# Performance work log

Measured on AMD Instinct MI355X. Metric: run time of the kernel, lower is better.

The kernel has to match this reference:

```python
"""Interleaved hybrid decoder trunk: 4 pre-norm residual layers over one shared residual stream.

Layer i uses token mixer (i mod 3): 0 = sliding-window GQA with attention sinks and a
shared T5 relative-position bias, 1 = short gated convolution (LFM2 style), 2 = causal
multi-scale pooling mixer (PoolFormer style). Every layer is followed by a dense SwiGLU FFN.
16 learned meta tokens are prepended before layer 0 and dropped after the final RMSNorm.

Inputs:  x (BATCH, SEQ, D_MODEL) float32 plus parameters (see setup_inputs).
Output:  (BATCH, SEQ, D_MODEL).
"""
import math
import jax, jax.numpy as jnp
from jax import lax

D_MODEL = 1024
BATCH = 2
SEQ = 8192
DEPTH = 4

N_MIXERS = 3
N_META = 16
RMS_EPS = 1e-6
N_HEADS = 16
N_KV_HEADS = 4
HEAD_DIM = 64
GROUP = N_HEADS // N_KV_HEADS
WINDOW = 128
BLOCK = 128
N_BUCKETS = 32
MAX_DISTANCE = 128
CONV_WIDTH = 3
POOL_WINDOWS = (2, 4, 8, 16)
N_POOL_GROUPS = len(POOL_WINDOWS)
POOL_GROUP_DIM = D_MODEL // N_POOL_GROUPS
D_FF = ((8 * D_MODEL + 3 * 256 - 1) // (3 * 256)) * 256
N_ATTN = len(range(0, DEPTH, N_MIXERS))
N_CONV = len(range(1, DEPTH, N_MIXERS))
N_POOL = len(range(2, DEPTH, N_MIXERS))


def rms_norm(x, g):
    xf = x.astype(jnp.float32)
    y = xf * lax.rsqrt(jnp.mean(xf * xf, axis=-1, keepdims=True) + RMS_EPS)
    return (y * g.astype(jnp.float32)).astype(x.dtype)


def rel_bucket(dist):
    """T5 unidirectional bucket of a causal distance (query_pos - key_pos >= 0)."""
    max_exact = N_BUCKETS // 2
    d = jnp.maximum(dist, 0)
    df = jnp.maximum(d, 1).astype(jnp.float32)
    large = max_exact + (jnp.log(df / max_exact) / math.log(MAX_DISTANCE / max_exact)
                         * (N_BUCKETS - max_exact)).astype(jnp.int32)
    large = jnp.minimum(large, N_BUCKETS - 1)
    return jnp.where(d < max_exact, d, large)


def rel_bias(rel_table, dist):
    """dist (...,) int -> bias (H, ...) float32."""
    b = rel_table.astype(jnp.float32)[rel_bucket(dist)]
    return jnp.moveaxis(b, -1, 0)


def sliding_window_attention(h, w_qkv, b_qkv, w_o, b_o, sinks, rel_table):
    """h (B, N_META + S, D). Real queries see all meta keys plus a causal window of 128 real keys."""
    bsz, L, _ = h.shape
    S = L - N_META
    nb = S // BLOCK
    qkv = h @ w_qkv + b_qkv
    q, k, v = jnp.split(qkv, [N_HEADS * HEAD_DIM, (N_HEADS + N_KV_HEADS) * HEAD_DIM], axis=-1)
    q = q.reshape(bsz, L, N_KV_HEADS, GROUP, HEAD_DIM) * (HEAD_DIM ** -0.5)
    k = k.reshape(bsz, L, N_KV_HEADS, HEAD_DIM)
    v = v.reshape(bsz, L, N_KV_HEADS, HEAD_DIM)
    qm, qr = q[:, :N_META], q[:, N_META:]
    km, kr = k[:, :N_META], k[:, N_META:]
    vm, vr = v[:, :N_META], v[:, N_META:]
    sink = sinks.astype(jnp.float32).reshape(N_KV_HEADS, GROUP)

    im = jnp.arange(N_META)
    dist_mm = im[:, None] - im[None, :]
    s_mm = jnp.einsum('bqkgd,bmkd->bkgqm', qm, km).astype(jnp.float32)
    s_mm = s_mm + rel_bias(rel_table, dist_mm).reshape(N_KV_HEADS, GROUP, N_META, N_META)
    s_mm = jnp.where(dist_mm >= 0, s_mm, -jnp.inf)
    sink_mm = jnp.broadcast_to(sink[None, :, :, None, None], s_mm.shape[:-1] + (1,))
    p_mm = jax.nn.softmax(jnp.concatenate([s_mm, sink_mm], axis=-1), axis=-1)[..., :N_META]
    o_m = jnp.einsum('bkgqm,bmkd->bqkgd', p_mm.astype(v.dtype), vm)
    o_m = o_m.reshape(bsz, N_META, N_HEADS * HEAD_DIM)

    qb = qr.reshape(bsz, nb, BLOCK, N_KV_HEADS, GROUP, HEAD_DIM)
    kb = jnp.pad(kr, ((0, 0), (BLOCK, 0), (0, 0), (0, 0))).reshape(bsz, nb + 1, BLOCK, N_KV_HEADS, HEAD_DIM)
    vb = jnp.pad(vr, ((0, 0), (BLOCK, 0), (0, 0), (0, 0))).reshape(bsz, nb + 1, BLOCK, N_KV_HEADS, HEAD_DIM)
    k_band = jnp.concatenate([kb[:, :-1], kb[:, 1:]], axis=2)
    v_band = jnp.concatenate([vb[:, :-1], vb[:, 1:]], axis=2)

    iq = jnp.arange(BLOCK)[:, None]
    jk = jnp.arange(2 * BLOCK)[None, :]
    dist_band = BLOCK + iq - jk
    blk = jnp.arange(nb)[:, None, None]
    valid = (dist_band >= 0) & (dist_band < WINDOW) & ((blk > 0) | (jk >= BLOCK))
    bias_band = rel_bias(rel_table, dist_band).reshape(N_KV_HEADS, GROUP, BLOCK, 2 * BLOCK)

    qpos = N_META + jnp.arange(nb)[:, None] * BLOCK + jnp.arange(BLOCK)[None, :]
    dist_meta = qpos[:, :, None] - im[None, None, :]
    bias_meta = jnp.moveaxis(rel_bias(rel_table, dist_meta), 0, 1)
    bias_meta = bias_meta.reshape(nb, N_KV_HEADS, GROUP, BLOCK, N_META)

    s_band = jnp.einsum('bnqkgd,bnskd->bnkgqs', qb, k_band).astype(jnp.float32) + bias_band
    s_band = jnp.where(valid[None, :, None, None], s_band, -jnp.inf)
    s_meta = jnp.einsum('bnqkgd,bmkd->bnkgqm', qb, km).astype(jnp.float32) + bias_meta[None]
    sink_b = jnp.broadcast_to(sink[None, None, :, :, None, None], s_band.shape[:-1] + (1,))
    p = jax.nn.softmax(jnp.concatenate([s_meta, s_band, sink_b], axis=-1), axis=-1)
    p_meta = p[..., :N_META].astype(v.dtype)
    p_band = p[..., N_META:N_META + 2 * BLOCK].astype(v.dtype)
    o_r = (jnp.einsum('bnkgqm,bmkd->bnqkgd', p_meta, vm)
           + jnp.einsum('bnkgqs,bnskd->bnqkgd', p_band, v_band))
    o_r = o_r.reshape(bsz, S, N_HEADS * HEAD_DIM)

    o = jnp.concatenate([o_m, o_r], axis=1)
    return o @ w_o + b_o


def short_conv_mixer(h, w_in, conv_w, w_out):
    """y = W_out( B * conv_w3( C * u ) ), [B, C, u] = W_in h; causal depthwise width-3 conv."""
    L = h.shape[1]
    gate_b, gate_c, u = jnp.split(h @ w_in, 3, axis=-1)
    z = gate_c * u
    zp = jnp.pad(z, ((0, 0), (CONV_WIDTH - 1, 0), (0, 0)))
    conv = sum(conv_w[t] * zp[:, t:t + L] for t in range(CONV_WIDTH))
    return (gate_b * conv) @ w_out


def pooling_mixer(h, w_pool, scale):
    """Four channel groups: trailing mean over 2/4/8/16 positions minus the token, per-group linear, per-channel scale."""
    bsz, L, D = h.shape
    hf = h.astype(jnp.float32).reshape(bsz, L, N_POOL_GROUPS, POOL_GROUP_DIM)
    cs = jnp.pad(lax.cumsum(hf, axis=1), ((0, 0), (1, 0), (0, 0), (0, 0)))
    t = jnp.arange(L)[:, None]
    win = jnp.array(POOL_WINDOWS, dtype=jnp.int32)[None, :]
    lo = jnp.maximum(t + 1 - win, 0)
    count = jnp.minimum(win, t + 1).astype(jnp.float32)
    lower = cs[:, lo, jnp.arange(N_POOL_GROUPS)[None, :], :]
    mix = (cs[:, 1:] - lower) / count[None, :, :, None] - hf
    out = jnp.einsum('blgc,gcd->blgd', mix.astype(h.dtype), w_pool).reshape(bsz, L, D)
    return out * scale


def swiglu(h, w_gate, w_up, w_down):
    return (jax.nn.silu(h @ w_gate) * (h @ w_up)) @ w_down


def setup_inputs(seed: int = 0) -> dict:
    key = jax.random.key(seed)
    ks = jax.random.split(key, 20)
    f32 = jnp.float32
    qkv_out = (N_HEADS + 2 * N_KV_HEADS) * HEAD_DIM
    nrm = lambda k, shape, s: jax.random.normal(k, shape, f32) * s
    return {
        "x": nrm(ks[0], (BATCH, SEQ, D_MODEL), 1.0),
        "meta_tokens": nrm(ks[1], (N_META, D_MODEL), 1.0),
        "rel_bias_table": nrm(ks[2], (N_BUCKETS, N_HEADS), 0.5),
        "norm_mix": 1.0 + nrm(ks[3], (DEPTH, D_MODEL), 0.02),
        "norm_ffn": 1.0 + nrm(ks[4], (DEPTH, D_MODEL), 0.02),
        "norm_final": 1.0 + nrm(ks[5], (D_MODEL,), 0.02),
        "attn_w_qkv": nrm(ks[6], (N_ATTN, D_MODEL, qkv_out), D_MODEL ** -0.5),
        "attn_b_qkv": nrm(ks[7], (N_ATTN, qkv_out), 0.02),
        "attn_w_o": nrm(ks[8], (N_ATTN, N_HEADS * HEAD_DIM, D_MODEL), (N_HEADS * HEAD_DIM) ** -0.5),
        "attn_b_o": nrm(ks[9], (N_ATTN, D_MODEL), 0.02),
        "attn_sinks": nrm(ks[10], (N_ATTN, N_HEADS), 1.0),
        "conv_w_in": nrm(ks[11], (N_CONV, D_MODEL, 3 * D_MODEL), D_MODEL ** -0.5),
        "conv_w": nrm(ks[12], (N_CONV, CONV_WIDTH, D_MODEL), CONV_WIDTH ** -0.5),
        "conv_w_out": nrm(ks[13], (N_CONV, D_MODEL, D_MODEL), D_MODEL ** -0.5),
        "pool_w": nrm(ks[14], (N_POOL, N_POOL_GROUPS, POOL_GROUP_DIM, POOL_GROUP_DIM), POOL_GROUP_DIM ** -0.5),
        "pool_scale": 1.0 + nrm(ks[15], (N_POOL, D_MODEL), 0.1),
        "ffn_w_gate": nrm(ks[16], (DEPTH, D_MODEL, D_FF), D_MODEL ** -0.5),
        "ffn_w_up": nrm(ks[17], (DEPTH, D_MODEL, D_FF), D_MODEL ** -0.5),
        "ffn_w_down": nrm(ks[18], (DEPTH, D_FF, D_MODEL), D_FF ** -0.5),
    }


def reference(x, meta_tokens, rel_bias_table, norm_mix, norm_ffn, norm_final,
              attn_w_qkv, attn_b_qkv, attn_w_o, attn_b_o, attn_sinks,
              conv_w_in, conv_w, conv_w_out,
              pool_w, pool_scale,
              ffn_w_gate, ffn_w_up, ffn_w_down):
    bsz = x.shape[0]
    meta = jnp.broadcast_to(meta_tokens.astype(x.dtype)[None], (bsz, N_META, D_MODEL))
    h = jnp.concatenate([meta, x], axis=1)
    for i in range(DEPTH):
        kind, j = i % N_MIXERS, i // N_MIXERS
        a = rms_norm(h, norm_mix[i])
        if kind == 0:
            m = sliding_window_attention(a, attn_w_qkv[j], attn_b_qkv[j], attn_w_o[j], attn_b_o[j],
                                         attn_sinks[j], rel_bias_table)
        elif kind == 1:
            m = short_conv_mixer(a, conv_w_in[j], conv_w[j], conv_w_out[j])
        else:
            m = pooling_mixer(a, pool_w[j], pool_scale[j])
        h = h + m.astype(h.dtype)
        h = h + swiglu(rms_norm(h, norm_ffn[i]), ffn_w_gate[i], ffn_w_up[i], ffn_w_down[i])
    h = rms_norm(h, norm_final)
    return h[:, N_META:]
```

## Files before the change

kernel.hip:

```cpp
#include <hip/hip_runtime.h>
#include <cstdio>
#include <cstdint>

#ifndef MK_N_LAUNCHES
#define MK_N_LAUNCHES 1
#endif
#ifndef PROBE_MASK
#define PROBE_MASK 0u
#endif
#ifndef PROBE_XBAR
#define PROBE_XBAR 0
#endif

#define LAS __attribute__((address_space(3)))
#define GAS __attribute__((address_space(1)))
typedef unsigned short bf16_t;
typedef short bf16x8 __attribute__((ext_vector_type(8)));
typedef short s16x4 __attribute__((ext_vector_type(4)));
typedef float f32x2 __attribute__((ext_vector_type(2)));
typedef float f32x4 __attribute__((ext_vector_type(4)));
typedef float f32x16 __attribute__((ext_vector_type(16)));
typedef unsigned u32x2 __attribute__((ext_vector_type(2)));
typedef unsigned u32x4 __attribute__((ext_vector_type(4)));
typedef __bf16 bf16x2_t __attribute__((ext_vector_type(2)));

constexpr int D = 1024, NB = 2, S = 8192, NMETA = 16, LSEQ = S + NMETA;
constexpr int MR = NB * S;
constexpr int MT = MR + NMETA;
constexpr int MP = 65 * 256;
constexpr int NH = 16, NKV = 4, HD = 64, NQKV = 1536, FF = 2816;
constexpr float EPS = 1e-6f;
constexpr float LOG2E = 1.4426950408889634f;
constexpr float QSCALE = 0.125f * LOG2E;
constexpr int NWAVES = 8, NTHR = 512;

constexpr size_t MiB = 1u << 20;
constexpr size_t WS_CTL = 0, CTL_ZERO_BYTES = 1 * MiB;
constexpr size_t WS_HMETA = 1 * MiB;
constexpr size_t WS_SSQ = 2 * MiB;
constexpr size_t WS_SSQM = 3 * MiB + 512 * 1024;
constexpr size_t WS_TB = 4 * MiB;
constexpr size_t WS_W = 5 * MiB;
constexpr size_t W_QKV = 0, W_O = 3 * MiB, W_ATT_STRIDE = 5 * MiB;
constexpr size_t W_CIN = 10 * MiB, W_COUT = 16 * MiB, W_POOL = 18 * MiB;
constexpr size_t W_FFN = 19 * MiB, W_FFN_STRIDE = 33 * MiB / 2, W_GU = 0, W_DN = 11 * MiB;
constexpr size_t WS_HB = 90 * MiB;
constexpr size_t WS_BIG = 123 * MiB;
constexpr size_t BIG_QKV = 0, BIG_O = 49 * MiB;
constexpr size_t BIG_GB = 0, BIG_Z = 33 * MiB, BIG_G = 66 * MiB;
constexpr size_t WS_END = 256 * MiB;
static_assert(W_FFN + 4 * W_FFN_STRIDE <= 85 * MiB && WS_W + 85 * MiB <= WS_HB, "weights");
static_assert(WS_HB + (size_t)MP * D * 2 <= WS_BIG && WS_BIG + (size_t)MP * FF * 2 <= WS_END, "ws map");

constexpr int CW_BAR = 4096;

constexpr int RING_BYTES = 131072;
constexpr int LDSCTL_OFF = RING_BYTES, MISC_OFF = LDSCTL_OFF + 320;
constexpr int LDS_BYTES = 147456;

__device__ __forceinline__ unsigned cvtpk(float lo, float hi) { f32x2 v = {lo, hi}; bf16x2_t b = __builtin_convertvector(v, bf16x2_t); return __builtin_bit_cast(unsigned, b); }
__device__ __forceinline__ float bf2f(unsigned short u) { return __builtin_bit_cast(float, (unsigned)u << 16); }
__device__ __forceinline__ float wave_sum(float v) {
#pragma unroll
    for (int o = 1; o < 64; o <<= 1) v += __shfl_xor(v, o);
    return v;
}
__device__ __forceinline__ int rowof(int b, int t) { return t < NMETA ? MR + t : b * S + (t - NMETA); }
__device__ __forceinline__ int bucket_of(int dist) {
    if (dist < 16) return dist < 0 ? 0 : dist;
    int v = 16 + (int)(log2f((float)dist * 0.0625f) * (16.0f / 3.0f));
    return v > 31 ? 31 : v;
}
#define LDS_WAIT() asm volatile("s_waitcnt lgkmcnt(0)" ::: "memory")
#define VM_WAIT() asm volatile("s_waitcnt vmcnt(0)" ::: "memory")

namespace pg8 {
constexpr int BM = 256, BK = 64, HALF = 128, HTB = HALF * BK * 2, STAGE_BYTES = 8 * HTB, NXCD = 8, WGM = 8;
__host__ __device__ __forceinline__ int lds_byte(int r, int c) { const int st = (r >> 4) * 2 + (c >> 5), rr = r & 15, cc = c & 31, ob = rr * 64 + cc * 2; return st * 1024 + (ob ^ (((ob >> 9) & 1) << 5)); }
__host__ __device__ __forceinline__ void stage_rc(int b, int& R, int& C) { const int st = b / 1024, sb = b % 1024, swz = sb ^ (((sb >> 9) & 1) << 5); R = (st >> 1) * 16 + swz / 64; C = (st & 1) * 32 + (swz % 64) / 2; }
__host__ __device__ __forceinline__ int perm32(int rho) { const int n = rho >> 4, i = rho & 15; return 8 * (i >> 2) + 4 * n + (i & 3); }

struct Unit { int pm, pn; };
struct Gemm { const bf16_t* A; const bf16_t* Bt; int lda, ldb, K, a_pn_off; };

struct StaticOrder {
    int nM, nN, nwg, G, c;
    __device__ void init(int nM_, int nN_, int G_, int c_) { nM = nM_; nN = nN_; nwg = nM * nN; G = G_; c = c_; }
    __device__ bool next(int i, Unit& u) const {
        const long L = (long)i * G + c; if (L >= nwg) return false;
        int wgid = (int)L; { const int q = nwg / NXCD, r = nwg % NXCD, xcd = wgid % NXCD, off = wgid / NXCD; wgid = (xcd < r ? xcd * (q + 1) : r * (q + 1) + (xcd - r) * q) + off; }
        const int nig = WGM * nN, gid = wgid / nig, fm = gid * WGM, gsz = (nM - fm) < WGM ? (nM - fm) : WGM;
        u.pm = fm + ((wgid % nig) % gsz); u.pn = (wgid % nig) / gsz; return true;
    }
};

__device__ __forceinline__ float rstd_of(const float* ssq, int row) {
    const f32x4* p = (const f32x4*)(ssq + (size_t)row * 16);
    const f32x4 a = p[0], b = p[1], c = p[2], d = p[3];
    const float s = ((a[0] + a[1]) + (a[2] + a[3])) + ((b[0] + b[1]) + (b[2] + b[3])) + ((c[0] + c[1]) + (c[2] + c[3])) + ((d[0] + d[1]) + (d[2] + d[3]));
    return __builtin_amdgcn_rsqf(s * (1.0f / D) + EPS);
}

struct EpiQKV {
    static constexpr bool PERM = true;
    bf16_t* O; const float* bias; const float* ssq;
    __device__ __forceinline__ void operator()(const f32x4 (&acc)[2][2][4][2], const Unit& u, int wr, int wc, int fr, int fq) const {
        const int row0 = u.pm * BM + wr * 64 + fr, col0 = u.pn * BM + wc * 32 + 8 * fq;
        const float sc = u.pn < 4 ? QSCALE : 1.0f;
        f32x4 bv[2][2];
#pragma unroll
        for (int bj = 0; bj < 2; ++bj)
#pragma unroll
            for (int n = 0; n < 2; ++n) bv[bj][n] = *(const f32x4*)(bias + col0 + bj * HALF + 4 * n);
#pragma unroll
        for (int ai = 0; ai < 2; ++ai)
#pragma unroll
            for (int m = 0; m < 4; ++m) {
                const int row = row0 + ai * HALF + m * 16; const float rs = rstd_of(ssq, row);
                bf16_t* rowp = O + (size_t)row * NQKV + col0;
#pragma unroll
                for (int bj = 0; bj < 2; ++bj) {
                    const f32x4 v0 = (acc[ai][bj][m][0] * rs + bv[bj][0]) * sc, v1 = (acc[ai][bj][m][1] * rs + bv[bj][1]) * sc;
                    u32x4 w; w.x = cvtpk(v0[0], v0[1]); w.y = cvtpk(v0[2], v0[3]); w.z = cvtpk(v1[0], v1[1]); w.w = cvtpk(v1[2], v1[3]);
                    *(u32x4*)(rowp + bj * HALF) = w;
                }
            }
    }
};
__device__ __forceinline__ float silu_mul(float g, float u) { return g * __builtin_amdgcn_rcpf(1.0f + __builtin_amdgcn_exp2f(-g * LOG2E)) * u; }
struct EpiSwiGLU {
    static constexpr bool PERM = true;
    bf16_t* O; const float* ssq;
    __device__ __forceinline__ void operator()(const f32x4 (&acc)[2][2][4][2], const Unit& u, int wr, int wc, int fr, int fq) const {
        const int row0 = u.pm * BM + wr * 64 + fr, col0 = u.pn * HALF + wc * 32 + 8 * fq;
#pragma unroll
        for (int ai = 0; ai < 2; ++ai)
#pragma unroll
            for (int m = 0; m < 4; ++m) {
                const int row = row0 + ai * HALF + m * 16; const float rs = rstd_of(ssq, row);
                const f32x4 g0 = acc[ai][0][m][0] * rs, g1 = acc[ai][0][m][1] * rs, u0 = acc[ai][1][m][0] * rs, u1 = acc[ai][1][m][1] * rs;
                u32x4 w; w.x = cvtpk(silu_mul(g0[0], u0[0]), silu_mul(g0[1], u0[1])); w.y = cvtpk(silu_mul(g0[2], u0[2]), silu_mul(g0[3], u0[3]));
                w.z = cvtpk(silu_mul(g1[0], u1[0]), silu_mul(g1[1], u1[1])); w.w = cvtpk(silu_mul(g1[2], u1[2]), silu_mul(g1[3], u1[3]));
                *(u32x4*)(O + (size_t)row * FF + col0) = w;
            }
    }
};
struct EpiConvIn {
    static constexpr bool PERM = true;
    bf16_t* GB; bf16_t* Z; const float* ssq;
    __device__ __forceinline__ void operator()(const f32x4 (&acc)[2][2][4][2], const Unit& u, int wr, int wc, int fr, int fq) const {
        const int row0 = u.pm * BM + wr * 64 + fr;
        if (u.pn < 4) {
            const int col0 = u.pn * BM + wc * 32 + 8 * fq;
#pragma unroll
            for (int ai = 0; ai < 2; ++ai)
#pragma unroll
                for (int m = 0; m < 4; ++m) {
                    const int row = row0 + ai * HALF + m * 16; const float rs = rstd_of(ssq, row);
                    bf16_t* rowp = GB + (size_t)row * D + col0;
#pragma unroll
                    for (int bj = 0; bj < 2; ++bj) {
                        const f32x4 v0 = acc[ai][bj][m][0] * rs, v1 = acc[ai][bj][m][1] * rs;
                        u32x4 w; w.x = cvtpk(v0[0], v0[1]); w.y = cvtpk(v0[2], v0[3]); w.z = cvtpk(v1[0], v1[1]); w.w = cvtpk(v1[2], v1[3]);
                        *(u32x4*)(rowp + bj * HALF) = w;
                    }
                }
        } else {
            const int col0 = (u.pn - 4) * HALF + wc * 32 + 8 * fq;
#pragma unroll
            for (int ai = 0; ai < 2; ++ai)
#pragma unroll
                for (int m = 0; m < 4; ++m) {
                    const int row = row0 + ai * HALF + m * 16; const float rs = rstd_of(ssq, row); const float r2 = rs * rs;
                    const f32x4 z0 = acc[ai][0][m][0] * acc[ai][1][m][0] * r2, z1 = acc[ai][0][m][1] * acc[ai][1][m][1] * r2;
                    u32x4 w; w.x = cvtpk(z0[0], z0[1]); w.y = cvtpk(z0[2], z0[3]); w.z = cvtpk(z1[0], z1[1]); w.w = cvtpk(z1[2], z1[3]);
                    *(u32x4*)(Z + (size_t)row * D + col0) = w;
                }
        }
    }
};
struct EpiResid {
    static constexpr bool PERM = false;
    const bf16_t* HBi; bf16_t* HBo; float* fout; float* ssq; const float* bias; const float* cscale; int rmask;
    __device__ __forceinline__ void operator()(const f32x4 (&acc)[2][2][4][2], const Unit& u, int wr, int wc, int fr, int fq) const {
        const int col0 = u.pn * BM + wc * 32 + 4 * fq;
        f32x4 bv[2][2], cs[2][2];
#pragma unroll
        for (int bj = 0; bj < 2; ++bj)
#pragma unroll
            for (int n = 0; n < 2; ++n) {
                bv[bj][n] = bias ? *(const f32x4*)(bias + col0 + bj * HALF + n * 16) : (f32x4){0.f, 0.f, 0.f, 0.f};
                cs[bj][n] = cscale ? *(const f32x4*)(cscale + col0 + bj * HALF + n * 16) : (f32x4){1.f, 1.f, 1.f, 1.f};
            }
        const size_t off0 = (size_t)(u.pm * BM + wr * 64 + fr) * D + col0;
        u32x2 cur[2][2], nxt[2][2];
#pragma unroll
        for (int bj = 0; bj < 2; ++bj)
#pragma unroll
            for (int n = 0; n < 2; ++n) cur[bj][n] = *(const u32x2*)(HBi + off0 + bj * HALF + n * 16);
#pragma unroll
        for (int gi = 0; gi < 8; ++gi) {
            const int ai = gi >> 2, m = gi & 3;
            if (gi < 7) { const size_t offn = off0 + (size_t)(((gi + 1) >> 2) * HALF + ((gi + 1) & 3) * 16) * D;
#pragma unroll
                for (int bj = 0; bj < 2; ++bj)
#pragma unroll
                    for (int n = 0; n < 2; ++n) nxt[bj][n] = *(const u32x2*)(HBi + offn + bj * HALF + n * 16); }
            const int srow = (u.pm * BM + ai * HALF + wr * 64 + m * 16 + fr) & rmask; const size_t soff = (size_t)srow * D + col0;
            float q = 0.f;
#pragma unroll
            for (int bj = 0; bj < 2; ++bj)
#pragma unroll
                for (int n = 0; n < 2; ++n) {
                    const u32x2 hb = cur[bj][n];
                    const f32x4 h4 = (f32x4){__builtin_bit_cast(float, hb.x << 16), __builtin_bit_cast(float, hb.x & 0xffff0000u), __builtin_bit_cast(float, hb.y << 16), __builtin_bit_cast(float, hb.y & 0xffff0000u)};
                    const f32x4 v = h4 + (acc[ai][bj][m][n] + bv[bj][n]) * cs[bj][n];
                    if (fout) *(f32x4*)(fout + soff + bj * HALF + n * 16) = v;
                    u32x2 w; w.x = cvtpk(v[0], v[1]); w.y = cvtpk(v[2], v[3]);
                    *(u32x2*)(HBo + soff + bj * HALF + n * 16) = w;
                    q += (v[0] * v[0] + v[1] * v[1]) + (v[2] * v[2] + v[3] * v[3]);
                }
            q += __shfl_xor(q, 16); q += __shfl_xor(q, 32);
            if (fq == 0) ssq[(size_t)srow * 16 + u.pn * 4 + wc] = q;
#pragma unroll
            for (int bj = 0; bj < 2; ++bj)
#pragma unroll
                for (int n = 0; n < 2; ++n) cur[bj][n] = nxt[bj][n];
        }
    }
};

template <class Epi>
__device__ __forceinline__ void gemm_phase(LAS unsigned char* lds, const Gemm g, const StaticOrder& S, const Epi& E, const int tid) {
    const int wid = __builtin_amdgcn_readfirstlane(tid >> 6), lane = tid & 63, wr = wid >> 2, wc = wid & 3, fr = lane & 15, fq = lane >> 4;
    const int K = g.K, nt = K / BK;
    unsigned voffA[2], voffB[2];
#pragma unroll
    for (int i = 0; i < 2; ++i) { int R, C; stage_rc(tid * 16 + i * 8192, R, C); const int Rb = Epi::PERM ? ((R & ~31) + perm32(R & 31)) : R;
        voffA[i] = (unsigned)(R * g.lda + C) * 2u; voffB[i] = (unsigned)(Rb * g.ldb + C) * 2u; }
    const size_t kstep = (size_t)(BK * 2);
    const size_t hstepA = (size_t)HALF * g.lda * 2, hstepB = (size_t)HALF * g.ldb * 2;
    const size_t tstepA = 2 * hstepA, tstepB = 2 * hstepB;
    const size_t pnoffA = (size_t)g.a_pn_off * 2;
    const unsigned ldsw = (unsigned)wid * 1024u;
    const int aoff = lds_byte(wr * 64 + fr, fq * 8), boff = lds_byte(wc * 32 + fr, fq * 8);
#define PG8_SA(b, h) (((b) * 2 + (h)) * HTB)
#define PG8_SB(b, h) ((4 + (b) * 2 + (h)) * HTB)
#define PG8_STAGE(bufoff, gbase, voff) do { _Pragma("unroll") for (int _i = 0; _i < 2; ++_i) \
        __builtin_amdgcn_global_load_lds((const unsigned*)((const char*)(gbase) + (voff)[_i]), (LAS unsigned*)(lds + (bufoff) + ldsw + _i * 8192), 16, 0, 0); } while (0)
#define PG8_LDA(dst, b, h) do { _Pragma("unroll") for (int m = 0; m < 4; ++m) _Pragma("unroll") for (int k = 0; k < 2; ++k) dst[m][k] = *(const LAS bf16x8*)(lds + PG8_SA(b, h) + aoff + m * 2048 + k * 1024); } while (0)
#define PG8_LDB(dst, b, h) do { _Pragma("unroll") for (int n = 0; n < 2; ++n) _Pragma("unroll") for (int k = 0; k < 2; ++k) dst[n][k] = *(const LAS bf16x8*)(lds + PG8_SB(b, h) + boff + n * 2048 + k * 1024); } while (0)
#define PG8_MMA(ai, bj, At, Bt) do { __builtin_amdgcn_s_setprio(1); _Pragma("unroll") for (int m = 0; m < 4; ++m) _Pragma("unroll") for (int n = 0; n < 2; ++n) _Pragma("unroll") for (int k = 0; k < 2; ++k) \
        acc[ai][bj][m][n] = __builtin_amdgcn_mfma_f32_16x16x32_bf16(Bt[n][k], At[m][k], acc[ai][bj][m][n], 0, 0, 0); __builtin_amdgcn_s_setprio(0); } while (0)
#define PG8_WAIT_V(n) asm volatile("s_waitcnt vmcnt(" #n ")" ::: "memory")
#define PG8_WAIT_L(n) asm volatile("s_waitcnt lgkmcnt(" #n ")" ::: "memory")
#define PG8_BAR __builtin_amdgcn_s_barrier()
#define PG8_SCHED __builtin_amdgcn_sched_barrier(0)
    Unit cur, nxt; int ui = 0;
    if (!S.next(0, cur)) return;
    f32x4 acc[2][2][4][2];
#pragma unroll
    for (int a = 0; a < 2; ++a)
#pragma unroll
        for (int b = 0; b < 2; ++b)
#pragma unroll
            for (int m = 0; m < 4; ++m)
#pragma unroll
                for (int n = 0; n < 2; ++n) acc[a][b][m][n] = (f32x4){0.f, 0.f, 0.f, 0.f};
    bf16x8 At[4][2], B0[2][2], B1[2][2];
    const char* cA = (const char*)g.A + (size_t)cur.pm * tstepA + (size_t)cur.pn * pnoffA; const char* cB = (const char*)g.Bt + (size_t)cur.pn * tstepB;
    PG8_STAGE(PG8_SB(0, 0), cB, voffB); PG8_STAGE(PG8_SB(0, 1), cB + hstepB, voffB); PG8_STAGE(PG8_SA(0, 0), cA, voffA); PG8_STAGE(PG8_SA(0, 1), cA + hstepA, voffA);
    if (wr == 1) PG8_BAR;
    PG8_WAIT_V(2); PG8_BAR;
    PG8_STAGE(PG8_SB(1, 0), cB + kstep, voffB); PG8_STAGE(PG8_SA(1, 0), cA + kstep, voffA); PG8_STAGE(PG8_SB(1, 1), cB + hstepB + kstep, voffB);
    PG8_WAIT_V(6); PG8_BAR;
    for (;;) {
        const bool has_next = S.next(ui + 1, nxt);
        const char* nA = has_next ? (const char*)g.A + (size_t)nxt.pm * tstepA + (size_t)nxt.pn * pnoffA : cA; const char* nB = has_next ? (const char*)g.Bt + (size_t)nxt.pn * tstepB : cB;
        for (int t = 0; t < nt; t += 2) {
            const bool last = (t == nt - 2);
            const char* a1 = cA + (size_t)(t + 1) * kstep;
            const char* a2 = last ? nA : cA + (size_t)(t + 2) * kstep; const char* b2 = last ? nB : cB + (size_t)(t + 2) * kstep;
            const char* a3 = a2 + kstep; const char* b3 = b2 + kstep;
            PG8_LDB(B0, 0, 0); PG8_LDB(B1, 0, 1); PG8_SCHED; PG8_LDA(At, 0, 0); PG8_STAGE(PG8_SA(1, 1), a1 + hstepA, voffA);
            PG8_WAIT_V(8); PG8_WAIT_L(0); PG8_BAR; PG8_MMA(0, 0, At, B0); PG8_MMA(0, 1, At, B1); PG8_BAR; PG8_SCHED;
            PG8_LDA(At, 0, 1); PG8_STAGE(PG8_SB(0, 0), b2, voffB); PG8_STAGE(PG8_SB(0, 1), b2 + hstepB, voffB); PG8_STAGE(PG8_SA(0, 0), a2, voffA);
            PG8_WAIT_V(8); PG8_WAIT_L(0); PG8_BAR; PG8_MMA(1, 0, At, B0); PG8_MMA(1, 1, At, B1); PG8_BAR; PG8_SCHED;
            PG8_LDB(B0, 1, 0); PG8_LDB(B1, 1, 1); PG8_SCHED; PG8_LDA(At, 1, 0); PG8_STAGE(PG8_SA(0, 1), a2 + hstepA, voffA);
            PG8_WAIT_V(8); PG8_WAIT_L(0); PG8_BAR; PG8_MMA(0, 0, At, B0); PG8_MMA(0, 1, At, B1); PG8_BAR; PG8_SCHED;
            PG8_LDA(At, 1, 1); PG8_STAGE(PG8_SB(1, 0), b3, voffB); PG8_STAGE(PG8_SB(1, 1), b3 + hstepB, voffB); PG8_STAGE(PG8_SA(1, 0), a3, voffA);
            PG8_WAIT_V(8); PG8_WAIT_L(0); PG8_BAR; PG8_MMA(1, 0, At, B0); PG8_MMA(1, 1, At, B1); PG8_BAR; PG8_SCHED;
        }
        if (wr == 0) PG8_BAR;
        E(acc, cur, wr, wc, fr, fq);
        if (!has_next) break;
#pragma unroll
        for (int a = 0; a < 2; ++a)
#pragma unroll
            for (int b = 0; b < 2; ++b)
#pragma unroll
                for (int m = 0; m < 4; ++m)
#pragma unroll
                    for (int n = 0; n < 2; ++n) acc[a][b][m][n] = (f32x4){0.f, 0.f, 0.f, 0.f};
        cur = nxt; cA = nA; cB = nB; ++ui;
        if (wr == 1) PG8_BAR;
    }
    PG8_WAIT_V(0);
    PG8_BAR;
#undef PG8_SA
#undef PG8_SB
#undef PG8_STAGE
#undef PG8_LDA
#undef PG8_LDB
#undef PG8_MMA
#undef PG8_WAIT_V
#undef PG8_WAIT_L
#undef PG8_BAR
#undef PG8_SCHED
}
}

namespace att {
constexpr int R = 288;
constexpr int K_OFF = 0, K_BYTES = 8 * R * 16, V_OFF = K_BYTES, V_BYTES = 2 * R * 64, TB_OFF = V_OFF + V_BYTES, TOTAL = TB_OFF + 4 * 256 * 4;
static_assert(TOTAL <= RING_BYTES, "attention LDS");
__device__ __forceinline__ s16x4 vtr(const LAS unsigned char* p) { return __builtin_amdgcn_ds_read_tr16_b64_v4i16((LAS s16x4*)p); }

template <int NT, bool META>
__device__ __forceinline__ void group(const LAS unsigned char* lds, const bf16_t* qkv, bf16_t* o, float sink2, int b, int kvh, int nblk, int g, int qs, int lane) {
    const int q = lane & 31, hi = lane >> 5, hq = 4 * kvh + g;
    int row; if (META) row = MR + (q < NMETA ? q : NMETA - 1); else row = b * S + nblk * 128 + 32 * qs + q;
    bf16x8 qf[4];
#pragma unroll
    for (int ds = 0; ds < 4; ++ds) qf[ds] = *(const bf16x8*)(qkv + (size_t)row * NQKV + hq * 64 + 16 * ds + 8 * hi);
    f32x16 sc[NT];
#pragma unroll
    for (int ti = 0; ti < NT; ++ti) {
        const int rb = ti == 0 ? 0 : 32 * (qs + ti);
        f32x16 a = {};
#pragma unroll
        for (int ds = 0; ds < 4; ++ds) { const bf16x8 kf = *(const LAS bf16x8*)(lds + K_OFF + (2 * ds + hi) * (R * 16) + (rb + q) * 16); a = __builtin_amdgcn_mfma_f32_32x32x16_bf16(kf, qf[ds], a, 0, 0, 0); }
        sc[ti] = a;
    }
    const LAS float* tb = (const LAS float*)(lds + TB_OFF) + g * 256;
    float mx = sink2;
    int base[16];
#pragma unroll
    for (int r = 0; r < 16; ++r) base[r] = (r & 3) + 8 * (r >> 2) + 4 * hi - q;
#pragma unroll
    for (int ti = 0; ti < NT; ++ti) {
        if (ti == 0) {
#pragma unroll
            for (int r = 0; r < 16; ++r) {
                float v = -1e30f;
                if (r < 8) {
                    const int kk = (r & 3) + 8 * (r >> 2) + 4 * hi;
                    if (META) { v = kk <= q ? sc[0][r] + tb[(q - kk) & 255] : -1e30f; }
                    else { int dist = NMETA + nblk * 128 + 32 * qs + q - kk; dist = dist > 255 ? 255 : dist; v = sc[0][r] + tb[dist]; }
                }
                sc[0][r] = v; mx = fmaxf(mx, v);
            }
        } else {
            const bool tile_ok = nblk > 0 || qs + ti - 1 >= 4;
#pragma unroll
            for (int r = 0; r < 16; ++r) {
                const float bias = tb[128 - 32 * (ti - 1) - base[r]];
                bool valid = tile_ok;
                if (ti == 1) valid = valid && base[r] >= 1;
                if (ti == 5) valid = valid && base[r] <= 0;
                const float v = valid ? sc[ti][r] + bias : -1e30f; sc[ti][r] = v; mx = fmaxf(mx, v);
            }
        }
    }
    mx = fmaxf(mx, __shfl_xor(mx, 32));
    float ls = 0.f;
#pragma unroll
    for (int ti = 0; ti < NT; ++ti)
#pragma unroll
        for (int r = 0; r < 16; ++r) { const float p = __builtin_amdgcn_exp2f(sc[ti][r] - mx); sc[ti][r] = p; ls += p; }
    ls += __shfl_xor(ls, 32); ls += __builtin_amdgcn_exp2f(sink2 - mx);
    f32x16 oT[2]; oT[0] = f32x16{}; oT[1] = f32x16{};
#pragma unroll
    for (int ti = 0; ti < NT; ++ti) {
        const int rb = ti == 0 ? 0 : 32 * (qs + ti);
#pragma unroll
        for (int s = 0; s < 2; ++s) {
            u32x4 pw; pw.x = cvtpk(sc[ti][8 * s + 0], sc[ti][8 * s + 1]); pw.y = cvtpk(sc[ti][8 * s + 2], sc[ti][8 * s + 3]); pw.z = cvtpk(sc[ti][8 * s + 4], sc[ti][8 * s + 5]); pw.w = cvtpk(sc[ti][8 * s + 6], sc[ti][8 * s + 7]);
            const bf16x8 pf = __builtin_bit_cast(bf16x8, pw);
#pragma unroll
            for (int dt = 0; dt < 2; ++dt) {
                const LAS unsigned char* vp = lds + V_OFF + dt * (R * 64) + (rb + 16 * s + 4 * hi + ((lane & 15) >> 2)) * 64 + ((lane >> 4) & 1) * 32 + (lane & 3) * 8;
                const s16x4 lo = vtr(vp), h4 = vtr(vp + 512);
                const bf16x8 vf = (bf16x8){lo[0], lo[1], lo[2], lo[3], h4[0], h4[1], h4[2], h4[3]};
                oT[dt] = __builtin_amdgcn_mfma_f32_32x32x16_bf16(vf, pf, oT[dt], 0, 0, 0);
            }
        }
    }
    const float inv = 1.0f / ls;
    if (!META || q < NMETA) {
#pragma unroll
        for (int dt = 0; dt < 2; ++dt)
#pragma unroll
            for (int rg = 0; rg < 4; ++rg) {
                u32x2 w; w.x = cvtpk(oT[dt][4 * rg + 0] * inv, oT[dt][4 * rg + 1] * inv); w.y = cvtpk(oT[dt][4 * rg + 2] * inv, oT[dt][4 * rg + 3] * inv);
                *(u32x2*)(o + (size_t)row * D + hq * 64 + 32 * dt + 8 * rg + 4 * hi) = w;
            }
    }
}

__device__ __forceinline__ void unit(LAS unsigned char* lds, const bf16_t* qkv, bf16_t* o, const float* TBg, const float* sinks, int b, int kvh, int nblk, int tid) {
    asm volatile("" : "+v"(tid));
    const int lane = tid & 63, wid = __builtin_amdgcn_readfirstlane(tid >> 6);
#pragma unroll
    for (int i = 0; i < 9; ++i) {
        const int task = tid + NTHR * i, isv = task >= 8 * R ? 1 : 0, rem = task - isv * 8 * R, row = rem >> 3, ch = rem & 7;
        int grow = -1;
        if (row < 32) { if (row < NMETA) grow = MR + row; }
        else { const int jk = row - 32; if (nblk < 64 && (nblk > 0 || jk >= 128)) grow = b * S + (nblk - 1) * 128 + jk; }
        u32x4 v = (u32x4){0u, 0u, 0u, 0u};
        if (grow >= 0) v = *(const u32x4*)(qkv + (size_t)grow * NQKV + 1024 + isv * 256 + kvh * 64 + ch * 8);
        const int dst = isv ? V_OFF + (ch >> 2) * (R * 64) + row * 64 + (ch & 3) * 16 : K_OFF + ch * (R * 16) + row * 16;
        *(LAS u32x4*)(lds + dst) = v;
    }
    { LAS float* tb = (LAS float*)(lds + TB_OFF); tb[tid] = TBg[(size_t)(4 * kvh) * 256 + tid]; tb[tid + 512] = TBg[(size_t)(4 * kvh) * 256 + tid + 512]; }
    __syncthreads();
    const int g = wid >> 1;
    const float sink2 = sinks[4 * kvh + g] * LOG2E;
    if (nblk < 64) {
#pragma unroll 1
        for (int i = 0; i < 2; ++i) group<6, false>(lds, qkv, o, sink2, b, kvh, nblk, g, 2 * (wid & 1) + i, lane);
    } else if ((wid & 1) == 0) {
        group<1, true>(lds, qkv, o, sink2, b, kvh, nblk, g, 0, lane);
    }
    __syncthreads();
}
}

namespace meta {
__device__ __forceinline__ bf16_t tobf(float v) { return (bf16_t)(cvtpk(v, 0.f) & 0xffffu); }
__device__ __forceinline__ void rstd4(const float* ssqm, int lane, float (&rs)[4]) {
    const f32x4* p = (const f32x4*)(ssqm + (lane & 15) * 64 + (lane >> 4) * 16);
    const f32x4 a = p[0], b = p[1], c = p[2], d = p[3];
    float s = ((a[0] + a[1]) + (a[2] + a[3])) + ((b[0] + b[1]) + (b[2] + b[3])) + ((c[0] + c[1]) + (c[2] + c[3])) + ((d[0] + d[1]) + (d[2] + d[3]));
    s += __shfl_xor(s, 16); s += __shfl_xor(s, 32);
    const float r = __builtin_amdgcn_rsqf(s * (1.0f / D) + EPS);
#pragma unroll
    for (int reg = 0; reg < 4; ++reg) rs[reg] = __shfl(r, 4 * (lane >> 4) + reg);
}
template <int NBF>
__device__ __forceinline__ void mma16(const bf16_t* A, int lda, const bf16_t* B0, const bf16_t* B1, int ldb, int K, f32x4& c0, f32x4& c1, int lane) {
    const int r = lane & 15, kq = lane >> 4;
    const bf16_t* ap = A + (size_t)r * lda + 8 * kq; const bf16_t* bp0 = B0 + (size_t)r * ldb + 8 * kq; const bf16_t* bp1 = B1 + (size_t)r * ldb + 8 * kq;
    for (int k = 0; k < K; k += 256) {
        bf16x8 a[8], b0[8], b1[8];
#pragma unroll
        for (int u = 0; u < 8; ++u) { a[u] = *(const bf16x8*)(ap + k + 32 * u); b0[u] = *(const bf16x8*)(bp0 + k + 32 * u); if (NBF == 2) b1[u] = *(const bf16x8*)(bp1 + k + 32 * u); }
#pragma unroll
        for (int u = 0; u < 8; ++u) { c0 = __builtin_amdgcn_mfma_f32_16x16x32_bf16(a[u], b0[u], c0, 0, 0, 0); if (NBF == 2) c1 = __builtin_amdgcn_mfma_f32_16x16x32_bf16(a[u], b1[u], c1, 0, 0, 0); }
    }
}
__device__ __forceinline__ void task_qkv(int task, const bf16_t* HB, const bf16_t* Wt, const float* bias, const float* ssqm, bf16_t* qkv, int lane) {
    const int n0 = 16 * task; f32x4 c0 = {0.f, 0.f, 0.f, 0.f}, c1 = c0;
    mma16<1>(HB + (size_t)MR * D, D, Wt + (size_t)n0 * D, Wt, D, D, c0, c1, lane);
    float rs[4]; rstd4(ssqm, lane, rs);
    const int n = n0 + (lane & 15); const float bv = bias[n], sc = n0 < 1024 ? QSCALE : 1.0f;
#pragma unroll
    for (int reg = 0; reg < 4; ++reg) { const int row = 4 * (lane >> 4) + reg; qkv[(size_t)(MR + row) * NQKV + n] = tobf((c0[reg] * rs[reg] + bv) * sc); }
}
__device__ __forceinline__ void task_gu(int task, const bf16_t* HB, const bf16_t* Wgu, const float* ssqm, bf16_t* act, int lane) {
    const int c = 16 * task; f32x4 c0 = {0.f, 0.f, 0.f, 0.f}, c1 = c0;
    const bf16_t* B0 = Wgu + (size_t)(256 * (c >> 7) + (c & 127)) * D;
    mma16<2>(HB + (size_t)MR * D, D, B0, B0 + (size_t)128 * D, D, D, c0, c1, lane);
    float rs[4]; rstd4(ssqm, lane, rs);
#pragma unroll
    for (int reg = 0; reg < 4; ++reg) { const int row = 4 * (lane >> 4) + reg; act[(size_t)(MR + row) * FF + c + (lane & 15)] = tobf(pg8::silu_mul(c0[reg] * rs[reg], c1[reg] * rs[reg])); }
}
__device__ __forceinline__ void task_cin(int task, const bf16_t* HB, const bf16_t* Wcin, const float* ssqm, bf16_t* GB, bf16_t* Z, int lane) {
    f32x4 c0 = {0.f, 0.f, 0.f, 0.f}, c1 = c0; float rs[4];
    if (task < 64) {
        const int n0 = 16 * task;
        mma16<1>(HB + (size_t)MR * D, D, Wcin + (size_t)n0 * D, Wcin, D, D, c0, c1, lane);
        rstd4(ssqm, lane, rs);
#pragma unroll
        for (int reg = 0; reg < 4; ++reg) { const int row = 4 * (lane >> 4) + reg; GB[(size_t)(MR + row) * D + n0 + (lane & 15)] = tobf(c0[reg] * rs[reg]); }
    } else {
        const int c = 16 * (task - 64);
        const bf16_t* B0 = Wcin + (size_t)(1024 + 256 * (c >> 7) + (c & 127)) * D;
        mma16<2>(HB + (size_t)MR * D, D, B0, B0 + (size_t)128 * D, D, D, c0, c1, lane);
        rstd4(ssqm, lane, rs);
#pragma unroll
        for (int reg = 0; reg < 4; ++reg) { const int row = 4 * (lane >> 4) + reg; Z[(size_t)(MR + row) * D + c + (lane & 15)] = tobf(c0[reg] * c1[reg] * rs[reg] * rs[reg]); }
    }
}
__device__ __forceinline__ void task_res(int task, const bf16_t* A, int lda, int a_pn_off, const bf16_t* Wt, int ldb, int K, const float* bias, const float* cscale, float* hmeta, bf16_t* HB, float* ssqm, int lane) {
    const int n0 = 16 * task; f32x4 c0 = {0.f, 0.f, 0.f, 0.f}, c1 = c0;
    mma16<1>(A + (size_t)MR * lda + (size_t)(n0 >> 8) * a_pn_off, lda, Wt + (size_t)n0 * ldb, Wt, ldb, K, c0, c1, lane);
    const int n = n0 + (lane & 15); const float bv = bias ? bias[n] : 0.f, cs = cscale ? cscale[n] : 1.0f;
#pragma unroll
    for (int reg = 0; reg < 4; ++reg) {
        const int row = 4 * (lane >> 4) + reg;
        const float v = hmeta[(size_t)row * D + n] + (c0[reg] + bv) * cs;
        hmeta[(size_t)row * D + n] = v; HB[(size_t)(MR + row) * D + n] = tobf(v);
        float q = v * v; q += __shfl_xor(q, 1); q += __shfl_xor(q, 2); q += __shfl_xor(q, 4); q += __shfl_xor(q, 8);
        if ((lane & 15) == 0) ssqm[row * 64 + task] = q;
    }
}
}

#define XB_TMO      128
#define XB_XCNT(j)  (256  + 64 * (j))
#define XB_XSUB(j)  (1280 + 64 * (j))
#define XB_XGEN(j)  (2304 + 64 * (j))
#define XB_TOP      3328
#define XB_TOPGEN   3392
#define XCD_BAR_WORDS 3456
#define XB_SPIN_CAP (1u << 18)
__device__ __forceinline__ unsigned xb_ld(unsigned* p)              { return __hip_atomic_load(p, __ATOMIC_RELAXED, __HIP_MEMORY_SCOPE_AGENT); }
__device__ __forceinline__ unsigned xb_add(unsigned* p, unsigned v) { return __hip_atomic_fetch_add(p, v, __ATOMIC_RELAXED, __HIP_MEMORY_SCOPE_AGENT); }
__device__ __forceinline__ unsigned xb_xcc_id() { return (unsigned)__builtin_amdgcn_s_getreg((3 << 11) | 20) & 0xFu; }
#define XB_SPIN(cond, bar) do { unsigned _sp = 0; while (cond) { __builtin_amdgcn_s_sleep(1); \
    if ((++_sp & 255u) == 0u) { if (xb_ld(&(bar)[XB_TMO])) break; if (_sp > XB_SPIN_CAP) { atomicAdd(&(bar)[XB_TMO], 1u); break; } } } } while (0)
struct XcdBarrier { unsigned* bar; unsigned x; volatile LAS unsigned* st; };
__device__ __forceinline__ XcdBarrier xcd_barrier_post(unsigned* bar, volatile LAS unsigned* st) {
    XcdBarrier b; b.bar = bar; b.x = xb_xcc_id(); b.st = st;
    if (threadIdx.x == 0) (void)xb_add(&bar[XB_XCNT(b.x)], 1u);
    return b;
}
__device__ __forceinline__ void xcd_barrier_complete(unsigned* bar, unsigned x, unsigned& nloc, unsigned& nx) {
    const unsigned G = gridDim.x * gridDim.y * gridDim.z;
    unsigned sum, cnt, mine, sp = 0u;
    for (;;) {
        sum = 0u; cnt = 0u; mine = 0u;
#pragma unroll
        for (unsigned j = 0; j < 16; ++j) { const unsigned c = xb_ld(&bar[XB_XCNT(j)]); sum += c; cnt += (c > 0u) ? 1u : 0u; mine = (j == x) ? c : mine; }
        if (sum == G) break;
        __builtin_amdgcn_s_sleep(1);
        if ((++sp & 255u) == 0u) { if (xb_ld(&bar[XB_TMO])) break; if (sp > XB_SPIN_CAP) { atomicAdd(&bar[XB_TMO], 1u); break; } }
    }
    nloc = mine > 0u ? mine : 1u; nx = cnt > 0u ? cnt : 1u;
}
__device__ __forceinline__ void xcd_barrier(const XcdBarrier& b) {
    asm volatile("s_waitcnt vmcnt(0)" ::: "memory");
    __syncthreads();
    if (threadIdx.x == 0) {
        unsigned* bar = b.bar;
        __builtin_amdgcn_s_waitcnt(0);
        unsigned nloc = b.st[0], nx = b.st[1];
        if (nloc == 0u) { xcd_barrier_complete(bar, b.x, nloc, nx); b.st[0] = nloc; b.st[1] = nx; }
        const unsigned old = xb_add(&bar[XB_XSUB(b.x)], 1u);
        const unsigned gen = old / nloc;
        if (old + 1u == (gen + 1u) * nloc) {
            __builtin_amdgcn_fence(__ATOMIC_RELEASE, "agent");
            asm volatile("s_waitcnt vmcnt(0)" ::: "memory");
            const unsigned og = xb_add(&bar[XB_TOP], 1u);
            const unsigned tg = og / nx;
            if (og + 1u == (tg + 1u) * nx) xb_add(&bar[XB_TOPGEN], 1u);
            else XB_SPIN(xb_ld(&bar[XB_TOPGEN]) == tg, bar);
            __builtin_amdgcn_fence(__ATOMIC_ACQUIRE, "agent");
            xb_add(&bar[XB_XGEN(b.x)], 1u);
            asm volatile("s_waitcnt vmcnt(0)" ::: "memory");
        } else {
            XB_SPIN(xb_ld(&bar[XB_XGEN(b.x)]) == gen, bar);
            __builtin_amdgcn_fence(__ATOMIC_ACQUIRE, "agent");
            asm volatile("s_waitcnt vmcnt(0)" ::: "memory");
        }
    }
    __syncthreads();
}

template <bool GAIN>
__device__ __forceinline__ void transpose_item(const float* W, int N, bf16_t* WT, int ldt, int k0, int n0, int drow0, const float* gain, LAS float* scr, int lane) {
    float w[32];
#pragma unroll
    for (int i = 0; i < 32; ++i) w[i] = W[(size_t)(k0 + 2 * i + (lane >> 5)) * N + n0 + (lane & 31)];
    const int c = lane & 7;
    f32x4 g0 = {1.f, 1.f, 1.f, 1.f}, g1 = g0;
    if (GAIN) { g0 = *(const f32x4*)(gain + k0 + 8 * c); g1 = *(const f32x4*)(gain + k0 + 8 * c + 4); }
#pragma unroll
    for (int i = 0; i < 32; ++i) scr[(2 * i + (lane >> 5)) * 33 + (lane & 31)] = w[i];
    LDS_WAIT(); asm volatile("" ::: "memory");
#pragma unroll
    for (int j = 0; j < 4; ++j) { const int n = (lane >> 3) + 8 * j; const LAS float* s = scr + (8 * c) * 33 + n;
        u32x4 o; o.x = cvtpk(s[0 * 33] * g0[0], s[1 * 33] * g0[1]); o.y = cvtpk(s[2 * 33] * g0[2], s[3 * 33] * g0[3]); o.z = cvtpk(s[4 * 33] * g1[0], s[5 * 33] * g1[1]); o.w = cvtpk(s[6 * 33] * g1[2], s[7 * 33] * g1[3]);
        *(u32x4*)(WT + (size_t)(drow0 + n) * ldt + k0 + 8 * c) = o; }
    LDS_WAIT(); asm volatile("" ::: "memory");
}

struct Args { const float* in[19]; float* out; unsigned char* ws; int ph_lo, ph_hi; };
constexpr int N_PHASES = 21;

__global__ void __launch_bounds__(NTHR, 2) mega_fwd(Args args) {
    extern __shared__ __attribute__((aligned(16))) unsigned char lds_raw[];
    LAS unsigned char* lds = (LAS unsigned char*)lds_raw;
    const int G = gridDim.x, bx = blockIdx.x;
    const int vcu = (G % 8 == 0) ? (bx % 8) * (G / 8) + bx / 8 : bx;
    for (int u = threadIdx.x; u < (LDS_BYTES - LDSCTL_OFF) / 4; u += NTHR) ((LAS unsigned*)(lds + LDSCTL_OFF))[u] = 0u;
    __syncthreads();
    XcdBarrier bar; bar.bar = (unsigned*)(args.ws + WS_CTL) + CW_BAR; bar.x = 0; bar.st = nullptr;
    if (MK_N_LAUNCHES == 1) bar = xcd_barrier_post((unsigned*)(args.ws + WS_CTL) + CW_BAR, (volatile LAS unsigned*)(lds + MISC_OFF) + 8);

#define IDS() int tid = threadIdx.x; asm volatile("" : "+v"(tid)); const int lane = tid & 63, wave = __builtin_amdgcn_readfirstlane(tid >> 6); \
    const int gw = vcu * NWAVES + wave, NGW = G * NWAVES, gtid = vcu * NTHR + tid, NGT = G * NTHR, mw = (G - 1 - bx) * NWAVES + wave; \
    (void)lane; (void)gw; (void)NGW; (void)gtid; (void)NGT; (void)mw

    for (int ph = args.ph_lo; ph < args.ph_hi; ++ph) {
        unsigned long long zoff = 0; asm volatile("" : "+s"(zoff));
        unsigned char* ws = args.ws + zoff;
        const float* x = args.in[0]; const float* meta_tok = args.in[1]; const float* rel_table = args.in[2];
        const float* norm_mix = args.in[3]; const float* norm_ffn = args.in[4]; const float* norm_final = args.in[5];
        const float* bqkv = args.in[7]; const float* bo = args.in[9]; const float* sinks = args.in[10];
        const float* conv_w = args.in[12]; const float* pool_scale = args.in[15];
        float* dout = args.out;
        float* hmeta = (float*)(ws + WS_HMETA); float* ssq = (float*)(ws + WS_SSQ); float* ssqm = (float*)(ws + WS_SSQM); float* TB = (float*)(ws + WS_TB);
        bf16_t* HB = (bf16_t*)(ws + WS_HB); unsigned char* wts = ws + WS_W; unsigned char* big = ws + WS_BIG;
        const int nrep = ((PROBE_MASK >> ph) & 1u) ? 2 : 1;
        for (int prep = 0; prep < nrep; ++prep) {
        const bool dry = prep + 1 < nrep;
        bf16_t* r_hb = dry ? (bf16_t*)(ws + 229 * MiB) : HB; float* r_ssq = dry ? (float*)(ws + 237 * MiB) : ssq; const int r_mask = dry ? 4095 : -1;
        float* r_fout = ph == 19 ? (dry ? (float*)(ws + 213 * MiB) : dout) : nullptr;
        if (ph == 0) {
            IDS();
            LAS float* scr = (LAS float*)(lds + wave * 16384);
            constexpr int I_ATT = 768 + 512, I_CONV = 1536 + 512, I_POOL = 128, I_FFN = 3 * 1408, NITEMS = 2 * I_ATT + I_CONV + I_POOL + 4 * I_FFN;
            for (int it = gw; it < NITEMS; it += NGW) {
                int r = it;
                if (r < 2 * I_ATT) {
                    const int j = r / I_ATT; r -= j * I_ATT; unsigned char* wl = wts + j * W_ATT_STRIDE;
                    if (r < 768) { const int kb = r / 48, nb = r % 48; transpose_item<true>(args.in[6] + (size_t)j * D * NQKV, NQKV, (bf16_t*)(wl + W_QKV), D, 64 * kb, 32 * nb, 32 * nb, norm_mix + (size_t)(3 * j) * D, scr, lane); }
                    else { r -= 768; const int kb = r / 32, nb = r % 32; transpose_item<false>(args.in[8] + (size_t)j * D * D, D, (bf16_t*)(wl + W_O), D, 64 * kb, 32 * nb, 32 * nb, nullptr, scr, lane); }
                    continue;
                }
                r -= 2 * I_ATT;
                if (r < I_CONV) {
                    if (r < 1536) { const int kb = r / 96, nb = r % 96, n0 = 32 * nb; int drow;
                        if (n0 < 1024) drow = n0; else { const int c = (n0 - 1024) & 1023, isu = n0 >= 2048 ? 1 : 0; drow = 1024 + 256 * (c >> 7) + 128 * isu + (c & 127); }
                        transpose_item<true>(args.in[11], 3 * D, (bf16_t*)(wts + W_CIN), D, 64 * kb, n0, drow, norm_mix + (size_t)1 * D, scr, lane); }
                    else { r -= 1536; const int kb = r / 32, nb = r % 32; transpose_item<false>(args.in[13], D, (bf16_t*)(wts + W_COUT), D, 64 * kb, 32 * nb, 32 * nb, nullptr, scr, lane); }
                    continue;
                }
                r -= I_CONV;
                if (r < I_POOL) { const int gi = r / 32; r -= gi * 32; const int kb = r / 8, nb = r % 8;
                    transpose_item<false>(args.in[14] + (size_t)gi * 256 * 256, 256, (bf16_t*)(wts + W_POOL), 256, 64 * kb, 32 * nb, gi * 256 + 32 * nb, nullptr, scr, lane); continue; }
                r -= I_POOL;
                { const int i = r / I_FFN; r -= i * I_FFN; unsigned char* wl = wts + W_FFN + i * W_FFN_STRIDE;
                  if (r < 2816) { const int isu = r >= 1408 ? 1 : 0; r -= isu * 1408; const int kb = r / 88, nb = r % 88, n0 = 32 * nb;
                      transpose_item<true>(args.in[16 + isu] + (size_t)i * D * FF, FF, (bf16_t*)(wl + W_GU), D, 64 * kb, n0, 256 * (n0 >> 7) + 128 * isu + (n0 & 127), norm_ffn + (size_t)i * D, scr, lane); }
                  else { r -= 2816; const int kb = r / 32, nb = r % 32; transpose_item<false>(args.in[18] + (size_t)i * FF * D, D, (bf16_t*)(wl + W_DN), FF, 64 * kb, 32 * nb, 32 * nb, nullptr, scr, lane); } }
            }
            for (int i = gtid; i < NH * 256; i += NGT) { const int h = i >> 8, dist = i & 255; TB[i] = rel_table[bucket_of(dist) * NH + h] * LOG2E; }
            for (int r0 = gw * 4; r0 < MT; r0 += NGW * 4) {
                f32x4 v[4][4];
#pragma unroll
                for (int q = 0; q < 4; ++q) { const int r = r0 + q; const float* src = r < MR ? x + (size_t)r * D : meta_tok + (size_t)(r - MR) * D; const f32x4* xr = (const f32x4*)src + lane;
#pragma unroll
                    for (int j = 0; j < 4; ++j) v[q][j] = xr[64 * j]; }
#pragma unroll
                for (int q = 0; q < 4; ++q) { const int r = r0 + q; float s = 0.f;
#pragma unroll
                    for (int j = 0; j < 4; ++j) s += (v[q][j][0] * v[q][j][0] + v[q][j][1] * v[q][j][1]) + (v[q][j][2] * v[q][j][2] + v[q][j][3] * v[q][j][3]);
                    s = wave_sum(s);
                    u32x2* o8 = (u32x2*)(HB + (size_t)r * D) + lane;
#pragma unroll
                    for (int j = 0; j < 4; ++j) { u32x2 w; w.x = cvtpk(v[q][j][0], v[q][j][1]); w.y = cvtpk(v[q][j][2], v[q][j][3]); o8[64 * j] = w; }
                    if (r >= MR) { f32x4* hm = (f32x4*)(hmeta + (size_t)(r - MR) * D) + lane;
#pragma unroll
                        for (int j = 0; j < 4; ++j) hm[64 * j] = v[q][j]; }
                    if (r < MR) { if (lane < 16) ssq[(size_t)r * 16 + lane] = lane == 0 ? s : 0.f; } else ssqm[(r - MR) * 64 + lane] = lane == 0 ? s : 0.f; }
            }
        } else if (ph == 20) {
            IDS();
            for (int r0 = gw * 4; r0 < MR; r0 += NGW * 4) {
                f32x4 v[4][4]; float p[4];
#pragma unroll
                for (int q = 0; q < 4; ++q) { const int r = r0 + q; p[q] = lane < 16 ? ssq[(size_t)r * 16 + lane] : 0.f; const f32x4* xr = (const f32x4*)(dout + (size_t)r * D) + lane;
#pragma unroll
                    for (int j = 0; j < 4; ++j) v[q][j] = xr[64 * j]; }
                const f32x4* gr = (const f32x4*)norm_final + lane; f32x4 gg[4];
#pragma unroll
                for (int j = 0; j < 4; ++j) gg[j] = gr[64 * j];
#pragma unroll
                for (int q = 0; q < 4; ++q) { const float rs = 1.0f / sqrtf(wave_sum(p[q]) * (1.0f / D) + EPS); f32x4* xr = (f32x4*)(dout + (size_t)(r0 + q) * D) + lane;
#pragma unroll
                    for (int j = 0; j < 4; ++j) xr[64 * j] = v[q][j] * rs * gg[j]; }
            }
        } else {
            const int li = ph <= 5 ? 0 : (ph <= 10 ? 1 : (ph <= 14 ? 2 : 3));
            const int first = li == 0 ? 1 : (li == 1 ? 6 : (li == 2 ? 11 : 15));
            const int last = li == 0 ? 5 : (li == 1 ? 10 : (li == 2 ? 14 : 19));
            unsigned char* wffn = wts + W_FFN + li * W_FFN_STRIDE;
            if (ph == last - 1) {
                { IDS(); pg8::Gemm g{HB, (const bf16_t*)(wffn + W_GU), D, D, D, 0}; pg8::StaticOrder So; So.init(64, 22, G, bx);
                  pg8::EpiSwiGLU E{(bf16_t*)big, ssq};
                  pg8::gemm_phase<pg8::EpiSwiGLU>(lds, g, So, E, tid); }
                { IDS(); for (int task = mw; task < 176; task += NGW) meta::task_gu(task, HB, (const bf16_t*)(wffn + W_GU), ssqm, (bf16_t*)big, lane); }
            } else if (ph == last) {
                { IDS(); pg8::Gemm g{(const bf16_t*)big, (const bf16_t*)(wffn + W_DN), FF, FF, FF, 0}; pg8::StaticOrder So; So.init(64, 4, G, bx);
                  pg8::EpiResid E{HB, r_hb, r_fout, r_ssq, nullptr, nullptr, r_mask};
                  pg8::gemm_phase<pg8::EpiResid>(lds, g, So, E, tid); }
                if (!dry) { IDS(); for (int task = mw; task < 64; task += NGW) meta::task_res(task, (const bf16_t*)big, FF, 0, (const bf16_t*)(wffn + W_DN), FF, FF, nullptr, nullptr, hmeta, HB, ssqm, lane); }
            } else if (li == 0 || li == 3) {
                const int j = li == 0 ? 0 : 1; unsigned char* wl = wts + j * W_ATT_STRIDE;
                bf16_t* qkv = (bf16_t*)(big + BIG_QKV); bf16_t* ob = (bf16_t*)(big + BIG_O);
                if (ph == first) {
                    { IDS(); pg8::Gemm g{HB, (const bf16_t*)(wl + W_QKV), D, D, D, 0}; pg8::StaticOrder So; So.init(64, 6, G, bx);
                      pg8::EpiQKV E{qkv, bqkv + (size_t)j * NQKV, ssq};
                      pg8::gemm_phase<pg8::EpiQKV>(lds, g, So, E, tid); }
                    { IDS(); for (int task = mw; task < 96; task += NGW) meta::task_qkv(task, HB, (const bf16_t*)(wl + W_QKV), bqkv + (size_t)j * NQKV, ssqm, qkv, lane); }
                } else if (ph == first + 1) {
                    for (int ui = vcu; ui < NB * NKV * 64 + NKV; ui += G) {
                        const bool mq = ui >= NB * NKV * 64; const int nblk = mq ? 64 : (ui & 63), bk = mq ? (ui - NB * NKV * 64) : (ui >> 6);
                        att::unit(lds, qkv, ob, TB, sinks + (size_t)j * NH, bk >> 2, bk & 3, nblk, threadIdx.x);
                    }
                } else {
                    { IDS(); pg8::Gemm g{ob, (const bf16_t*)(wl + W_O), D, D, D, 0}; pg8::StaticOrder So; So.init(64, 4, G, bx);
                      pg8::EpiResid E{HB, r_hb, nullptr, r_ssq, bo + (size_t)j * D, nullptr, r_mask};
                      pg8::gemm_phase<pg8::EpiResid>(lds, g, So, E, tid); }
                    if (!dry) { IDS(); for (int task = mw; task < 64; task += NGW) meta::task_res(task, ob, D, 0, (const bf16_t*)(wl + W_O), D, D, bo + (size_t)j * D, nullptr, hmeta, HB, ssqm, lane); }
                }
            } else if (li == 1) {
                bf16_t* GBb = (bf16_t*)(big + BIG_GB); bf16_t* Zb = (bf16_t*)(big + BIG_Z); bf16_t* Gb = (bf16_t*)(big + BIG_G);
                if (ph == first) {
                    { IDS(); pg8::Gemm g{HB, (const bf16_t*)(wts + W_CIN), D, D, D, 0}; pg8::StaticOrder So; So.init(64, 12, G, bx);
                      pg8::EpiConvIn E{GBb, Zb, ssq};
                      pg8::gemm_phase<pg8::EpiConvIn>(lds, g, So, E, tid); }
                    { IDS(); for (int task = mw; task < 128; task += NGW) meta::task_cin(task, HB, (const bf16_t*)(wts + W_CIN), ssqm, GBb, Zb, lane); }
                } else if (ph == first + 1) {
                    IDS();
                    for (int it = gtid; it < MT * 128; it += NGT) {
                        const int r = it >> 7, c8 = (it & 127) * 8;
                        int r1, r2;
                        if (r < MR) { const int s = r & (S - 1); r1 = s >= 1 ? r - 1 : MR + 15; r2 = s >= 2 ? r - 2 : MR + 14 + s; }
                        else { const int m = (r - MR) & 15; r1 = m >= 1 ? r - 1 : -1; r2 = m >= 2 ? r - 2 : -1; }
                        const u32x4 z0 = *(const u32x4*)(Zb + (size_t)r * D + c8);
                        u32x4 z1 = (u32x4){0u, 0u, 0u, 0u}, z2 = (u32x4){0u, 0u, 0u, 0u};
                        if (r1 >= 0) z1 = *(const u32x4*)(Zb + (size_t)r1 * D + c8);
                        if (r2 >= 0) z2 = *(const u32x4*)(Zb + (size_t)r2 * D + c8);
                        const u32x4 gb = *(const u32x4*)(GBb + (size_t)r * D + c8);
                        const float* w0 = conv_w + c8; const float* w1 = conv_w + D + c8; const float* w2 = conv_w + 2 * D + c8;
                        u32x4 ov;
#pragma unroll
                        for (int e = 0; e < 4; ++e) {
                            const unsigned a0 = z0[e], a1 = z1[e], a2 = z2[e], ag = gb[e];
                            const float lo = bf2f((unsigned short)(ag & 0xffffu)) * (w2[2 * e] * bf2f((unsigned short)(a0 & 0xffffu)) + w1[2 * e] * bf2f((unsigned short)(a1 & 0xffffu)) + w0[2 * e] * bf2f((unsigned short)(a2 & 0xffffu)));
                            const float hi = bf2f((unsigned short)(ag >> 16)) * (w2[2 * e + 1] * bf2f((unsigned short)(a0 >> 16)) + w1[2 * e + 1] * bf2f((unsigned short)(a1 >> 16)) + w0[2 * e + 1] * bf2f((unsigned short)(a2 >> 16)));
                            ov[e] = cvtpk(lo, hi);
                        }
                        *(u32x4*)(Gb + (size_t)r * D + c8) = ov;
                    }
                } else {
                    { IDS(); pg8::Gemm g{Gb, (const bf16_t*)(wts + W_COUT), D, D, D, 0}; pg8::StaticOrder So; So.init(64, 4, G, bx);
                      pg8::EpiResid E{HB, r_hb, nullptr, r_ssq, nullptr, nullptr, r_mask};
                      pg8::gemm_phase<pg8::EpiResid>(lds, g, So, E, tid); }
                    if (!dry) { IDS(); for (int task = mw; task < 64; task += NGW) meta::task_res(task, Gb, D, 0, (const bf16_t*)(wts + W_COUT), D, D, nullptr, nullptr, hmeta, HB, ssqm, lane); }
                }
            } else {
                bf16_t* MIX = (bf16_t*)big;
                if (ph == first) {
                    IDS();
                    LAS float* rsl = (LAS float*)lds;
                    const float* gmix = norm_mix + (size_t)2 * D;
                    for (int ui = vcu; ui < NB * 128 + 1; ui += G) {
                        const bool mq = ui >= NB * 128; const int b = mq ? 0 : (ui >> 7), t0 = mq ? 0 : NMETA + (ui & 127) * 64;
                        __syncthreads();
                        if (tid < 79) { const int t = t0 - 15 + tid; float rs = 0.f;
                            if (t >= 0 && t < LSEQ) { const int row = rowof(b, t); float s = 0.f;
                                if (row < MR) { const f32x4* p = (const f32x4*)(ssq + (size_t)row * 16);
#pragma unroll
                                    for (int k = 0; k < 4; ++k) { const f32x4 a = p[k]; s += (a[0] + a[1]) + (a[2] + a[3]); } }
                                else { const f32x4* p = (const f32x4*)(ssqm + (size_t)(row - MR) * 64);
#pragma unroll
                                    for (int k = 0; k < 16; ++k) { const f32x4 a = p[k]; s += (a[0] + a[1]) + (a[2] + a[3]); } }
                                rs = 1.0f / sqrtf(s * (1.0f / D) + EPS); }
                            rsl[tid] = rs; }
                        __syncthreads();
                        const int c = 2 * tid, win = 2 << (c >> 8);
                        const f32x2 gg = *(const f32x2*)(gmix + c);
#define POOL_A(t) ({ const int _t = (t); f32x2 _a = (f32x2){0.f, 0.f}; if (_t >= 0) { const int _row = rowof(b, _t); const unsigned _hb = *(const unsigned*)(HB + (size_t)_row * D + c); \
                            const f32x2 _h = (f32x2){__builtin_bit_cast(float, _hb << 16), __builtin_bit_cast(float, _hb & 0xffff0000u)}; const float _rs = rsl[_t - (t0 - 15)]; _a = _h * _rs * gg; } _a; })
                        f32x2 Ssum = (f32x2){0.f, 0.f};
                        for (int jj = 1; jj < win; ++jj) Ssum += POOL_A(t0 - jj);
                        const int tend = mq ? NMETA : t0 + 64;
                        for (int t = t0; t < tend; ++t) {
                            const f32x2 at = POOL_A(t); Ssum += at;
                            const int cnt = win < t + 1 ? win : t + 1; const float ic = 1.0f / (float)cnt;
                            const f32x2 mx = Ssum * ic - at;
                            *(unsigned*)(MIX + (size_t)rowof(b, t) * D + c) = cvtpk(mx[0], mx[1]);
                            Ssum -= POOL_A(t - win + 1);
                        }
#undef POOL_A
                    }
                    __syncthreads();
                } else {
                    { IDS(); pg8::Gemm g{MIX, (const bf16_t*)(wts + W_POOL), D, 256, 256, 256}; pg8::StaticOrder So; So.init(64, 4, G, bx);
                      pg8::EpiResid E{HB, r_hb, nullptr, r_ssq, nullptr, pool_scale, r_mask};
                      pg8::gemm_phase<pg8::EpiResid>(lds, g, So, E, tid); }
                    if (!dry) { IDS(); for (int task = mw; task < 64; task += NGW) meta::task_res(task, MIX, D, 256, (const bf16_t*)(wts + W_POOL), 256, 256, nullptr, pool_scale, hmeta, HB, ssqm, lane); }
                }
            }
        }
        if (MK_N_LAUNCHES == 1 && dry) xcd_barrier(bar);
        }
        if (MK_N_LAUNCHES == 1 && ph + 1 < args.ph_hi) { xcd_barrier(bar); for (int xb = 0; xb < PROBE_XBAR; ++xb) xcd_barrier(bar); }
    }
#undef IDS
}

extern "C" void kernel_launch(void* const* d_in, const int* in_sizes, int n_in, void* d_out, int out_size, void* d_ws, size_t ws_size, hipStream_t stream) {
    static int grid = 0;
    if (grid == 0) {
        if (n_in != 19 || out_size != MR * D || ws_size < WS_END) { fprintf(stderr, "kernel_launch: unexpected shapes (n_in %d out %d ws %zu)\n", n_in, out_size, ws_size); grid = -1; return; }
        int dev = 0, cus = 0, per_cu = 0;
        if (hipGetDevice(&dev) != hipSuccess || hipDeviceGetAttribute(&cus, hipDeviceAttributeMultiprocessorCount, dev) != hipSuccess) { grid = -1; return; }
        if (hipFuncSetAttribute((const void*)mega_fwd, hipFuncAttributeMaxDynamicSharedMemorySize, LDS_BYTES) != hipSuccess) { fprintf(stderr, "kernel_launch: hipFuncSetAttribute failed\n"); grid = -1; return; }
        if (hipOccupancyMaxActiveBlocksPerMultiprocessor(&per_cu, (const void*)mega_fwd, NTHR, LDS_BYTES) != hipSuccess || per_cu < 1) { fprintf(stderr, "kernel_launch: occupancy query says %d blocks/CU\n", per_cu); }
        (void)hipGetLastError();
        grid = cus;
    }
    if (grid < 0) return;
    if (hipMemsetAsync((char*)d_ws + WS_CTL, 0, CTL_ZERO_BYTES, stream) != hipSuccess) { fprintf(stderr, "kernel_launch: memset failed\n"); return; }
    Args a{};
    for (int i = 0; i < 19; ++i) a.in[i] = (const float*)d_in[i];
    a.out = (float*)d_out; a.ws = (unsigned char*)d_ws;
    if (MK_N_LAUNCHES == 1) {
        a.ph_lo = 0; a.ph_hi = N_PHASES;
        hipLaunchKernelGGL(mega_fwd, dim3(grid), dim3(NTHR), LDS_BYTES, stream, a);
    } else {
        for (int ph = 0; ph < N_PHASES; ++ph) { a.ph_lo = ph; a.ph_hi = ph + 1; hipLaunchKernelGGL(mega_fwd, dim3(grid), dim3(NTHR), LDS_BYTES, stream, a); }
    }
}
```

Baseline: 1.937 ms.

## Fuse pooling mix with its projection GEMM and overlap weight conversion with later phases

```diff
diff --git a/kernel.hip b/kernel.hip
--- a/kernel.hip
+++ b/kernel.hip
@@ -48,6 +48,7 @@
 constexpr size_t WS_BIG = 123 * MiB;
 constexpr size_t BIG_QKV = 0, BIG_O = 49 * MiB;
 constexpr size_t BIG_GB = 0, BIG_Z = 33 * MiB, BIG_G = 66 * MiB;
+constexpr size_t WS_HB2 = 213 * MiB;
 constexpr size_t WS_END = 256 * MiB;
 static_assert(W_FFN + 4 * W_FFN_STRIDE <= 85 * MiB && WS_W + 85 * MiB <= WS_HB, "weights");
 static_assert(WS_HB + (size_t)MP * D * 2 <= WS_BIG && WS_BIG + (size_t)MP * FF * 2 <= WS_END, "ws map");
@@ -417,8 +418,8 @@
         int grow = -1;
         if (row < 32) { if (row < NMETA) grow = MR + row; }
         else { const int jk = row - 32; if (nblk < 64 && (nblk > 0 || jk >= 128)) grow = b * S + (nblk - 1) * 128 + jk; }
-        u32x4 v = (u32x4){0u, 0u, 0u, 0u};
-        if (grow >= 0) v = *(const u32x4*)(qkv + (size_t)grow * NQKV + 1024 + isv * 256 + kvh * 64 + ch * 8);
+        u32x4 v = *(const u32x4*)(qkv + (size_t)(grow >= 0 ? grow : MR) * NQKV + 1024 + isv * 256 + kvh * 64 + ch * 8);
+        if (grow < 0) v = (u32x4){0u, 0u, 0u, 0u};
         const int dst = isv ? V_OFF + (ch >> 2) * (R * 64) + row * 64 + (ch & 3) * 16 : K_OFF + ch * (R * 16) + row * 16;
         *(LAS u32x4*)(lds + dst) = v;
     }
@@ -503,6 +504,107 @@
         hmeta[(size_t)row * D + n] = v; HB[(size_t)(MR + row) * D + n] = tobf(v);
         float q = v * v; q += __shfl_xor(q, 1); q += __shfl_xor(q, 2); q += __shfl_xor(q, 4); q += __shfl_xor(q, 8);
         if ((lane & 15) == 0) ssqm[row * 64 + task] = q;
+    }
+}
+}
+
+namespace pool {
+constexpr int RSL_OFF = MISC_OFF + 128;
+static_assert(RSL_OFF + 79 * 4 <= LDS_BYTES, "pool LDS");
+__device__ __forceinline__ int mix_off(int row, int ch  ) { return row * 2048 + ((ch ^ (row & 7)) << 4); }
+
+template <int WIN>
+__device__ __forceinline__ void mix_rows(LAS unsigned char* lds, const bf16_t* HB, const float* gmix, int b, int t0, int nrows, bool mq, int tid) {
+    const LAS float* rsl = (const LAS float*)(lds + RSL_OFF);
+    const int c = 2 * tid;
+    const f32x2 gg = *(const f32x2*)(gmix + c);
+    unsigned hv[79];
+#pragma unroll
+    for (int p = 16 - WIN; p < 79; ++p) {
+        int t = t0 - 15 + p; t = t < 0 ? 0 : (t > t0 + nrows - 1 ? t0 + nrows - 1 : t);
+        const int row = t < NMETA ? MR + t : b * S + (t - NMETA); hv[p] = *(const unsigned*)(HB + (size_t)row * D + c);
+    }
+#define POOL_AV(p) ((f32x2){__builtin_bit_cast(float, hv[p] << 16), __builtin_bit_cast(float, hv[p] & 0xffff0000u)} * rsl[p] * gg)
+    f32x2 Ssum = (f32x2){0.f, 0.f};
+#pragma unroll
+    for (int p = 16 - WIN; p < 15; ++p) Ssum += POOL_AV(p);
+#pragma unroll
+    for (int i = 0; i < 64; ++i) {
+        const int p = 15 + i; const f32x2 at = POOL_AV(p); Ssum += at;
+        const int tt = t0 + i; const float ic = (tt + 1 >= WIN) ? (1.0f / WIN) : __builtin_amdgcn_rcpf((float)(tt + 1));
+        const f32x2 mx = Ssum * ic - at;
+        *(LAS unsigned*)(lds + mix_off(i, tid >> 2) + (tid & 3) * 4) = cvtpk(mx[0], mx[1]);
+        Ssum -= POOL_AV(p - WIN + 1);
+    }
+#undef POOL_AV
+    (void)mq;
+}
+
+__device__ __forceinline__ void unit(LAS unsigned char* lds, const bf16_t* HB, bf16_t* HBo, float* hmeta, const float* ssq, float* ssqo, float* ssqm, int rmask, const bf16_t* Wp, const float* gmix, const float* scale, int b, int t0, bool mq, int tid) {
+    asm volatile("" : "+v"(tid));
+    const int lane = tid & 63, w = __builtin_amdgcn_readfirstlane(tid >> 6);
+    const int nrows = mq ? NMETA : 64, nrt = mq ? 1 : 4;
+    LAS float* rsl = (LAS float*)(lds + RSL_OFF);
+    __syncthreads();
+    if (tid < 79) { const int t = t0 - 15 + tid; float rs = 0.f;
+        if (t >= 0 && t < t0 + nrows) { float s = 0.f;
+            if (t >= NMETA) { const f32x4* p = (const f32x4*)(ssq + (size_t)(b * S + t - NMETA) * 16);
+#pragma unroll
+                for (int k = 0; k < 4; ++k) { const f32x4 a = p[k]; s += (a[0] + a[1]) + (a[2] + a[3]); } }
+            else { const f32x4* p = (const f32x4*)(ssqm + (size_t)t * 64);
+#pragma unroll
+                for (int k = 0; k < 16; ++k) { const f32x4 a = p[k]; s += (a[0] + a[1]) + (a[2] + a[3]); } }
+            rs = 1.0f / sqrtf(s * (1.0f / D) + EPS); }
+        rsl[tid] = rs; }
+    __syncthreads();
+    const int grp = w >> 1;
+    if (grp == 0) mix_rows<2>(lds, HB, gmix, b, t0, nrows, mq, tid);
+    else if (grp == 1) mix_rows<4>(lds, HB, gmix, b, t0, nrows, mq, tid);
+    else if (grp == 2) mix_rows<8>(lds, HB, gmix, b, t0, nrows, mq, tid);
+    else mix_rows<16>(lds, HB, gmix, b, t0, nrows, mq, tid);
+    __syncthreads();
+    const int g = w >> 1, nbase = 256 * g + 128 * (w & 1);
+    const int tr = lane & 15, kq = lane >> 4;
+    const bf16_t* wrow = Wp + (size_t)(nbase + tr) * 256 + 8 * kq;
+    const size_t grow0 = mq ? (size_t)MR : (size_t)b * S + (t0 - NMETA);
+    float q[4] = {0.f, 0.f, 0.f, 0.f};
+    bf16x8 b0[8], b1[8];
+#define POOL_LOADB(dst, ct) do { _Pragma("unroll") for (int ks = 0; ks < 8; ++ks) dst[ks] = *(const bf16x8*)(wrow + (size_t)(ct) * 16 * 256 + ks * 32); } while (0)
+#define POOL_COMPUTE(bf, ct) do { \
+        const int n0 = nbase + 16 * (ct) + 4 * kq; \
+        const f32x4 sc4 = *(const f32x4*)(scale + n0); \
+        u32x2 hbv[4]; \
+        _Pragma("unroll") for (int rt = 0; rt < 4; ++rt) if (rt < nrt) hbv[rt] = *(const u32x2*)(HB + (grow0 + 16 * rt + tr) * D + n0); \
+        _Pragma("unroll") for (int rt = 0; rt < 4; ++rt) if (rt < nrt) { \
+            f32x4 acc = {0.f, 0.f, 0.f, 0.f}; const int row = 16 * rt + tr; \
+            _Pragma("unroll") for (int ks = 0; ks < 8; ++ks) { const bf16x8 af = *(const LAS bf16x8*)(lds + mix_off(row, 32 * g + 4 * ks + kq)); acc = __builtin_amdgcn_mfma_f32_16x16x32_bf16(bf[ks], af, acc, 0, 0, 0); } \
+            const u32x2 hb = hbv[rt]; \
+            const f32x4 h4 = (f32x4){__builtin_bit_cast(float, hb.x << 16), __builtin_bit_cast(float, hb.x & 0xffff0000u), __builtin_bit_cast(float, hb.y << 16), __builtin_bit_cast(float, hb.y & 0xffff0000u)}; \
+            const f32x4 v = h4 + acc * sc4; \
+            u32x2 o; o.x = cvtpk(v[0], v[1]); o.y = cvtpk(v[2], v[3]); \
+            *(u32x2*)(HBo + ((grow0 + row) & (size_t)(long)rmask) * D + n0) = o; \
+            if (mq && rmask == -1) *(f32x4*)(hmeta + (size_t)row * D + n0) = v; \
+            q[rt] += (v[0] * v[0] + v[1] * v[1]) + (v[2] * v[2] + v[3] * v[3]); } } while (0)
+    POOL_LOADB(b0, 0);
+#pragma unroll 1
+    for (int ct = 0; ct < 8; ct += 2) {
+        POOL_LOADB(b1, ct + 1);
+        POOL_COMPUTE(b0, ct);
+        if (ct + 2 < 8) POOL_LOADB(b0, ct + 2);
+        POOL_COMPUTE(b1, ct + 1);
+    }
+#undef POOL_LOADB
+#undef POOL_COMPUTE
+#pragma unroll
+    for (int rt = 0; rt < 4; ++rt) if (rt < nrt) {
+        float s = q[rt]; s += __shfl_xor(s, 16); s += __shfl_xor(s, 32);
+        if (lane < 16) {
+            const int row = 16 * rt + lane;
+            if (!mq) { float* p = ssqo + ((grow0 + row) & (size_t)(long)rmask) * 16; p[w] = s; p[8 + w] = 0.f; }
+            else if (rmask == -1) { float* p = ssqm + (size_t)row * 64; p[w] = s;
+#pragma unroll
+                for (int k = 1; k < 8; ++k) p[8 * k + w] = 0.f; }
+        }
     }
 }
 }
@@ -568,26 +670,67 @@
     __syncthreads();
 }
 
-template <bool GAIN>
-__device__ __forceinline__ void transpose_item(const float* W, int N, bf16_t* WT, int ldt, int k0, int n0, int drow0, const float* gain, LAS float* scr, int lane) {
-    float w[32];
-#pragma unroll
-    for (int i = 0; i < 32; ++i) w[i] = W[(size_t)(k0 + 2 * i + (lane >> 5)) * N + n0 + (lane & 31)];
-    const int c = lane & 7;
+struct Args { const float* in[19]; float* out; unsigned char* ws; int ph_lo, ph_hi; };
+constexpr int N_PHASES = 20;
+
+constexpr int I_ATT = 768 + 512, I_CONV = 1536 + 512, I_POOL = 128, I_FFN = 3 * 1408, NITEMS = 2 * I_ATT + I_CONV + I_POOL + 4 * I_FFN;
+struct CvItem { const float* src; bf16_t* dst; const float* gain; int N, ldt; };
+__device__ __forceinline__ CvItem cv_decode(int it, const Args& args, unsigned char* wts) {
+    const float* norm_mix = args.in[3]; const float* norm_ffn = args.in[4];
+    CvItem c; int r = it;
+    if (r < 2 * I_ATT) {
+        const int j = r / I_ATT; r -= j * I_ATT; unsigned char* wl = wts + j * W_ATT_STRIDE;
+        if (r < 768) { const int kb = r / 48, nb = r % 48; c.src = args.in[6] + (size_t)j * D * NQKV + (size_t)(64 * kb) * NQKV + 32 * nb; c.N = NQKV; c.dst = (bf16_t*)(wl + W_QKV) + (size_t)(32 * nb) * D + 64 * kb; c.ldt = D; c.gain = norm_mix + (size_t)(3 * j) * D + 64 * kb; }
+        else { r -= 768; const int kb = r / 32, nb = r % 32; c.src = args.in[8] + (size_t)j * D * D + (size_t)(64 * kb) * D + 32 * nb; c.N = D; c.dst = (bf16_t*)(wl + W_O) + (size_t)(32 * nb) * D + 64 * kb; c.ldt = D; c.gain = nullptr; }
+        return c;
+    }
+    r -= 2 * I_ATT;
+    if (r < I_CONV) {
+        if (r < 1536) { const int kb = r / 96, nb = r % 96, n0 = 32 * nb; int drow;
+            if (n0 < 1024) drow = n0; else { const int cc = (n0 - 1024) & 1023, isu = n0 >= 2048 ? 1 : 0; drow = 1024 + 256 * (cc >> 7) + 128 * isu + (cc & 127); }
+            c.src = args.in[11] + (size_t)(64 * kb) * (3 * D) + n0; c.N = 3 * D; c.dst = (bf16_t*)(wts + W_CIN) + (size_t)drow * D + 64 * kb; c.ldt = D; c.gain = norm_mix + (size_t)1 * D + 64 * kb; }
+        else { r -= 1536; const int kb = r / 32, nb = r % 32; c.src = args.in[13] + (size_t)(64 * kb) * D + 32 * nb; c.N = D; c.dst = (bf16_t*)(wts + W_COUT) + (size_t)(32 * nb) * D + 64 * kb; c.ldt = D; c.gain = nullptr; }
+        return c;
+    }
+    r -= I_CONV;
+    if (r < I_POOL) { const int gi = r / 32; r -= gi * 32; const int kb = r / 8, nb = r % 8;
+        c.src = args.in[14] + (size_t)gi * 256 * 256 + (size_t)(64 * kb) * 256 + 32 * nb; c.N = 256; c.dst = (bf16_t*)(wts + W_POOL) + (size_t)(gi * 256 + 32 * nb) * 256 + 64 * kb; c.ldt = 256; c.gain = nullptr; return c; }
+    r -= I_POOL;
+    { const int i = r / I_FFN; r -= i * I_FFN; unsigned char* wl = wts + W_FFN + i * W_FFN_STRIDE;
+      if (r < 2816) { const int isu = r >= 1408 ? 1 : 0; r -= isu * 1408; const int kb = r / 88, nb = r % 88, n0 = 32 * nb;
+          c.src = args.in[16 + isu] + (size_t)i * D * FF + (size_t)(64 * kb) * FF + n0; c.N = FF; c.dst = (bf16_t*)(wl + W_GU) + (size_t)(256 * (n0 >> 7) + 128 * isu + (n0 & 127)) * D + 64 * kb; c.ldt = D; c.gain = norm_ffn + (size_t)i * D + 64 * kb; }
+      else { r -= 2816; const int kb = r / 32, nb = r % 32; c.src = args.in[18] + (size_t)i * FF * D + (size_t)(64 * kb) * D + 32 * nb; c.N = D; c.dst = (bf16_t*)(wl + W_DN) + (size_t)(32 * nb) * FF + 64 * kb; c.ldt = FF; c.gain = nullptr; } }
+    return c;
+}
+__device__ __forceinline__ void cv_load(const CvItem& c, float (&w)[32], int lane) {
+#pragma unroll
+    for (int i = 0; i < 32; ++i) w[i] = c.src[(size_t)(2 * i + (lane >> 5)) * c.N + (lane & 31)];
+}
+__device__ __forceinline__ void cv_store(const CvItem& c, const float (&w)[32], LAS float* scr, int lane) {
+    const int ch = lane & 7;
     f32x4 g0 = {1.f, 1.f, 1.f, 1.f}, g1 = g0;
-    if (GAIN) { g0 = *(const f32x4*)(gain + k0 + 8 * c); g1 = *(const f32x4*)(gain + k0 + 8 * c + 4); }
+    if (c.gain) { g0 = *(const f32x4*)(c.gain + 8 * ch); g1 = *(const f32x4*)(c.gain + 8 * ch + 4); }
 #pragma unroll
     for (int i = 0; i < 32; ++i) scr[(2 * i + (lane >> 5)) * 33 + (lane & 31)] = w[i];
     LDS_WAIT(); asm volatile("" ::: "memory");
 #pragma unroll
-    for (int j = 0; j < 4; ++j) { const int n = (lane >> 3) + 8 * j; const LAS float* s = scr + (8 * c) * 33 + n;
-        u32x4 o; o.x = cvtpk(s[0 * 33] * g0[0], s[1 * 33] * g0[1]); o.y = cvtpk(s[2 * 33] * g0[2], s[3 * 33] * g0[3]); o.z = cvtpk(s[4 * 33] * g1[0], s[5 * 33] * g1[1]); o.w = cvtpk(s[6 * 33] * g1[2], s[7 * 33] * g1[3]);
-        *(u32x4*)(WT + (size_t)(drow0 + n) * ldt + k0 + 8 * c) = o; }
+    for (int j = 0; j < 4; ++j) { const int n = (lane >> 3) + 8 * j; const LAS float* sp = scr + (8 * ch) * 33 + n;
+        u32x4 o; o.x = cvtpk(sp[0 * 33] * g0[0], sp[1 * 33] * g0[1]); o.y = cvtpk(sp[2 * 33] * g0[2], sp[3 * 33] * g0[3]); o.z = cvtpk(sp[4 * 33] * g1[0], sp[5 * 33] * g1[1]); o.w = cvtpk(sp[6 * 33] * g1[2], sp[7 * 33] * g1[3]);
+        *(u32x4*)(c.dst + (size_t)n * c.ldt + 8 * ch) = o; }
     LDS_WAIT(); asm volatile("" ::: "memory");
 }
-
-struct Args { const float* in[19]; float* out; unsigned char* ws; int ph_lo, ph_hi; };
-constexpr int N_PHASES = 21;
+template <int NI>
+__device__ __forceinline__ void cv_run(const Args& args, unsigned char* wts, int a1, int n1, int a2, int n2, int cw, int NCW, LAS float* scr, int lane) {
+    const int total = n1 + n2;
+    for (int base = cw; base < total; base += NCW * NI) {
+        CvItem it[NI]; float w[NI][32]; bool ok[NI];
+#pragma unroll
+        for (int k = 0; k < NI; ++k) { const int idx = base + NCW * k; ok[k] = idx < total; const int id = ok[k] ? idx : base; it[k] = cv_decode(id < n1 ? a1 + id : a2 + (id - n1), args, wts); if (ok[k]) cv_load(it[k], w[k], lane); }
+#pragma unroll
+        for (int k = 0; k < NI; ++k) if (ok[k]) cv_store(it[k], w[k], scr, lane);
+    }
+}
+
 
 __global__ void __launch_bounds__(NTHR, 2) mega_fwd(Args args) {
     extern __shared__ __attribute__((aligned(16))) unsigned char lds_raw[];
@@ -612,41 +755,16 @@
         const float* conv_w = args.in[12]; const float* pool_scale = args.in[15];
         float* dout = args.out;
         float* hmeta = (float*)(ws + WS_HMETA); float* ssq = (float*)(ws + WS_SSQ); float* ssqm = (float*)(ws + WS_SSQM); float* TB = (float*)(ws + WS_TB);
-        bf16_t* HB = (bf16_t*)(ws + WS_HB); unsigned char* wts = ws + WS_W; unsigned char* big = ws + WS_BIG;
+        bf16_t* HB = (bf16_t*)(ws + (ph >= 12 ? WS_HB2 : WS_HB)); unsigned char* wts = ws + WS_W; unsigned char* big = ws + WS_BIG;
         const int nrep = ((PROBE_MASK >> ph) & 1u) ? 2 : 1;
         for (int prep = 0; prep < nrep; ++prep) {
         const bool dry = prep + 1 < nrep;
-        bf16_t* r_hb = dry ? (bf16_t*)(ws + 229 * MiB) : HB; float* r_ssq = dry ? (float*)(ws + 237 * MiB) : ssq; const int r_mask = dry ? 4095 : -1;
-        float* r_fout = ph == 19 ? (dry ? (float*)(ws + 213 * MiB) : dout) : nullptr;
+        bf16_t* r_hb = dry ? (bf16_t*)(ws + 250 * MiB) : HB; float* r_ssq = dry ? (float*)(ws + 252 * MiB) : ssq; const int r_mask = dry ? 1023 : -1;
+        float* r_fout = ph == 18 ? (dry ? (float*)(ws + 246 * MiB) : dout) : nullptr;
         if (ph == 0) {
             IDS();
             LAS float* scr = (LAS float*)(lds + wave * 16384);
-            constexpr int I_ATT = 768 + 512, I_CONV = 1536 + 512, I_POOL = 128, I_FFN = 3 * 1408, NITEMS = 2 * I_ATT + I_CONV + I_POOL + 4 * I_FFN;
-            for (int it = gw; it < NITEMS; it += NGW) {
-                int r = it;
-                if (r < 2 * I_ATT) {
-                    const int j = r / I_ATT; r -= j * I_ATT; unsigned char* wl = wts + j * W_ATT_STRIDE;
-                    if (r < 768) { const int kb = r / 48, nb = r % 48; transpose_item<true>(args.in[6] + (size_t)j * D * NQKV, NQKV, (bf16_t*)(wl + W_QKV), D, 64 * kb, 32 * nb, 32 * nb, norm_mix + (size_t)(3 * j) * D, scr, lane); }
-                    else { r -= 768; const int kb = r / 32, nb = r % 32; transpose_item<false>(args.in[8] + (size_t)j * D * D, D, (bf16_t*)(wl + W_O), D, 64 * kb, 32 * nb, 32 * nb, nullptr, scr, lane); }
-                    continue;
-                }
-                r -= 2 * I_ATT;
-                if (r < I_CONV) {
-                    if (r < 1536) { const int kb = r / 96, nb = r % 96, n0 = 32 * nb; int drow;
-                        if (n0 < 1024) drow = n0; else { const int c = (n0 - 1024) & 1023, isu = n0 >= 2048 ? 1 : 0; drow = 1024 + 256 * (c >> 7) + 128 * isu + (c & 127); }
-                        transpose_item<true>(args.in[11], 3 * D, (bf16_t*)(wts + W_CIN), D, 64 * kb, n0, drow, norm_mix + (size_t)1 * D, scr, lane); }
-                    else { r -= 1536; const int kb = r / 32, nb = r % 32; transpose_item<false>(args.in[13], D, (bf16_t*)(wts + W_COUT), D, 64 * kb, 32 * nb, 32 * nb, nullptr, scr, lane); }
-                    continue;
-                }
-                r -= I_CONV;
-                if (r < I_POOL) { const int gi = r / 32; r -= gi * 32; const int kb = r / 8, nb = r % 8;
-                    transpose_item<false>(args.in[14] + (size_t)gi * 256 * 256, 256, (bf16_t*)(wts + W_POOL), 256, 64 * kb, 32 * nb, gi * 256 + 32 * nb, nullptr, scr, lane); continue; }
-                r -= I_POOL;
-                { const int i = r / I_FFN; r -= i * I_FFN; unsigned char* wl = wts + W_FFN + i * W_FFN_STRIDE;
-                  if (r < 2816) { const int isu = r >= 1408 ? 1 : 0; r -= isu * 1408; const int kb = r / 88, nb = r % 88, n0 = 32 * nb;
-                      transpose_item<true>(args.in[16 + isu] + (size_t)i * D * FF, FF, (bf16_t*)(wl + W_GU), D, 64 * kb, n0, 256 * (n0 >> 7) + 128 * isu + (n0 & 127), norm_ffn + (size_t)i * D, scr, lane); }
-                  else { r -= 2816; const int kb = r / 32, nb = r % 32; transpose_item<false>(args.in[18] + (size_t)i * FF * D, D, (bf16_t*)(wl + W_DN), FF, 64 * kb, 32 * nb, 32 * nb, nullptr, scr, lane); } }
-            }
+            cv_run<2>(args, wts, 0, I_ATT, 2 * I_ATT + I_CONV + I_POOL, I_FFN, gw, NGW, scr, lane);
             for (int i = gtid; i < NH * 256; i += NGT) { const int h = i >> 8, dist = i & 255; TB[i] = rel_table[bucket_of(dist) * NH + h] * LOG2E; }
             for (int r0 = gw * 4; r0 < MT; r0 += NGW * 4) {
                 f32x4 v[4][4];
@@ -667,7 +785,7 @@
                         for (int j = 0; j < 4; ++j) hm[64 * j] = v[q][j]; }
                     if (r < MR) { if (lane < 16) ssq[(size_t)r * 16 + lane] = lane == 0 ? s : 0.f; } else ssqm[(r - MR) * 64 + lane] = lane == 0 ? s : 0.f; }
             }
-        } else if (ph == 20) {
+        } else if (ph == 19) {
             IDS();
             for (int r0 = gw * 4; r0 < MR; r0 += NGW * 4) {
                 f32x4 v[4][4]; float p[4];
@@ -684,15 +802,20 @@
                     for (int j = 0; j < 4; ++j) xr[64 * j] = v[q][j] * rs * gg[j]; }
             }
         } else {
-            const int li = ph <= 5 ? 0 : (ph <= 10 ? 1 : (ph <= 14 ? 2 : 3));
-            const int first = li == 0 ? 1 : (li == 1 ? 6 : (li == 2 ? 11 : 15));
-            const int last = li == 0 ? 5 : (li == 1 ? 10 : (li == 2 ? 14 : 19));
+            const int li = ph <= 5 ? 0 : (ph <= 10 ? 1 : (ph <= 13 ? 2 : 3));
+            const int first = li == 0 ? 1 : (li == 1 ? 6 : (li == 2 ? 11 : 14));
+            const int last = li == 0 ? 5 : (li == 1 ? 10 : (li == 2 ? 13 : 18));
             unsigned char* wffn = wts + W_FFN + li * W_FFN_STRIDE;
             if (ph == last - 1) {
                 { IDS(); pg8::Gemm g{HB, (const bf16_t*)(wffn + W_GU), D, D, D, 0}; pg8::StaticOrder So; So.init(64, 22, G, bx);
                   pg8::EpiSwiGLU E{(bf16_t*)big, ssq};
                   pg8::gemm_phase<pg8::EpiSwiGLU>(lds, g, So, E, tid); }
                 { IDS(); for (int task = mw; task < 176; task += NGW) meta::task_gu(task, HB, (const bf16_t*)(wffn + W_GU), ssqm, (bf16_t*)big, lane); }
+                if (li < 3 && !dry && bx >= G / 2) {
+                    IDS(); LAS float* scr = (LAS float*)(lds + wave * 16384);
+                    const int a1 = li == 0 ? 2 * I_ATT : (li == 1 ? 2 * I_ATT + I_CONV : I_ATT), n1 = li == 0 ? 0 : (li == 1 ? I_POOL : I_ATT);
+                    cv_run<4>(args, wts, a1, n1, 2 * I_ATT + I_CONV + I_POOL + (li + 1) * I_FFN, I_FFN, (bx - G / 2) * NWAVES + wave, (G - G / 2) * NWAVES, scr, lane);
+                }
             } else if (ph == last) {
                 { IDS(); pg8::Gemm g{(const bf16_t*)big, (const bf16_t*)(wffn + W_DN), FF, FF, FF, 0}; pg8::StaticOrder So; So.init(64, 4, G, bx);
                   pg8::EpiResid E{HB, r_hb, r_fout, r_ssq, nullptr, nullptr, r_mask};
@@ -706,6 +829,10 @@
                       pg8::EpiQKV E{qkv, bqkv + (size_t)j * NQKV, ssq};
                       pg8::gemm_phase<pg8::EpiQKV>(lds, g, So, E, tid); }
                     { IDS(); for (int task = mw; task < 96; task += NGW) meta::task_qkv(task, HB, (const bf16_t*)(wl + W_QKV), bqkv + (size_t)j * NQKV, ssqm, qkv, lane); }
+                    if (li == 0 && !dry && bx >= G / 2) {
+                        IDS(); LAS float* scr = (LAS float*)(lds + wave * 16384);
+                        cv_run<4>(args, wts, 2 * I_ATT, I_CONV, 0, 0, (bx - G / 2) * NWAVES + wave, (G - G / 2) * NWAVES, scr, lane);
+                    }
                 } else if (ph == first + 1) {
                     for (int ui = vcu; ui < NB * NKV * 64 + NKV; ui += G) {
                         const bool mq = ui >= NB * NKV * 64; const int nblk = mq ? 64 : (ui & 63), bk = mq ? (ui - NB * NKV * 64) : (ui >> 6);
@@ -732,9 +859,9 @@
                         if (r < MR) { const int s = r & (S - 1); r1 = s >= 1 ? r - 1 : MR + 15; r2 = s >= 2 ? r - 2 : MR + 14 + s; }
                         else { const int m = (r - MR) & 15; r1 = m >= 1 ? r - 1 : -1; r2 = m >= 2 ? r - 2 : -1; }
                         const u32x4 z0 = *(const u32x4*)(Zb + (size_t)r * D + c8);
-                        u32x4 z1 = (u32x4){0u, 0u, 0u, 0u}, z2 = (u32x4){0u, 0u, 0u, 0u};
-                        if (r1 >= 0) z1 = *(const u32x4*)(Zb + (size_t)r1 * D + c8);
-                        if (r2 >= 0) z2 = *(const u32x4*)(Zb + (size_t)r2 * D + c8);
+                        u32x4 z1 = *(const u32x4*)(Zb + (size_t)(r1 >= 0 ? r1 : r) * D + c8), z2 = *(const u32x4*)(Zb + (size_t)(r2 >= 0 ? r2 : r) * D + c8);
+                        if (r1 < 0) z1 = (u32x4){0u, 0u, 0u, 0u};
+                        if (r2 < 0) z2 = (u32x4){0u, 0u, 0u, 0u};
                         const u32x4 gb = *(const u32x4*)(GBb + (size_t)r * D + c8);
                         const float* w0 = conv_w + c8; const float* w1 = conv_w + D + c8; const float* w2 = conv_w + 2 * D + c8;
                         u32x4 ov;
@@ -754,48 +881,11 @@
                     if (!dry) { IDS(); for (int task = mw; task < 64; task += NGW) meta::task_res(task, Gb, D, 0, (const bf16_t*)(wts + W_COUT), D, D, nullptr, nullptr, hmeta, HB, ssqm, lane); }
                 }
             } else {
-                bf16_t* MIX = (bf16_t*)big;
-                if (ph == first) {
-                    IDS();
-                    LAS float* rsl = (LAS float*)lds;
-                    const float* gmix = norm_mix + (size_t)2 * D;
-                    for (int ui = vcu; ui < NB * 128 + 1; ui += G) {
-                        const bool mq = ui >= NB * 128; const int b = mq ? 0 : (ui >> 7), t0 = mq ? 0 : NMETA + (ui & 127) * 64;
-                        __syncthreads();
-                        if (tid < 79) { const int t = t0 - 15 + tid; float rs = 0.f;
-                            if (t >= 0 && t < LSEQ) { const int row = rowof(b, t); float s = 0.f;
-                                if (row < MR) { const f32x4* p = (const f32x4*)(ssq + (size_t)row * 16);
-#pragma unroll
-                                    for (int k = 0; k < 4; ++k) { const f32x4 a = p[k]; s += (a[0] + a[1]) + (a[2] + a[3]); } }
-                                else { const f32x4* p = (const f32x4*)(ssqm + (size_t)(row - MR) * 64);
-#pragma unroll
-                                    for (int k = 0; k < 16; ++k) { const f32x4 a = p[k]; s += (a[0] + a[1]) + (a[2] + a[3]); } }
-                                rs = 1.0f / sqrtf(s * (1.0f / D) + EPS); }
-                            rsl[tid] = rs; }
-                        __syncthreads();
-                        const int c = 2 * tid, win = 2 << (c >> 8);
-                        const f32x2 gg = *(const f32x2*)(gmix + c);
-#define POOL_A(t) ({ const int _t = (t); f32x2 _a = (f32x2){0.f, 0.f}; if (_t >= 0) { const int _row = rowof(b, _t); const unsigned _hb = *(const unsigned*)(HB + (size_t)_row * D + c); \
-                            const f32x2 _h = (f32x2){__builtin_bit_cast(float, _hb << 16), __builtin_bit_cast(float, _hb & 0xffff0000u)}; const float _rs = rsl[_t - (t0 - 15)]; _a = _h * _rs * gg; } _a; })
-                        f32x2 Ssum = (f32x2){0.f, 0.f};
-                        for (int jj = 1; jj < win; ++jj) Ssum += POOL_A(t0 - jj);
-                        const int tend = mq ? NMETA : t0 + 64;
-                        for (int t = t0; t < tend; ++t) {
-                            const f32x2 at = POOL_A(t); Ssum += at;
-                            const int cnt = win < t + 1 ? win : t + 1; const float ic = 1.0f / (float)cnt;
-                            const f32x2 mx = Ssum * ic - at;
-                            *(unsigned*)(MIX + (size_t)rowof(b, t) * D + c) = cvtpk(mx[0], mx[1]);
-                            Ssum -= POOL_A(t - win + 1);
-                        }
-#undef POOL_A
-                    }
-                    __syncthreads();
-                } else {
-                    { IDS(); pg8::Gemm g{MIX, (const bf16_t*)(wts + W_POOL), D, 256, 256, 256}; pg8::StaticOrder So; So.init(64, 4, G, bx);
-                      pg8::EpiResid E{HB, r_hb, nullptr, r_ssq, nullptr, pool_scale, r_mask};
-                      pg8::gemm_phase<pg8::EpiResid>(lds, g, So, E, tid); }
-                    if (!dry) { IDS(); for (int task = mw; task < 64; task += NGW) meta::task_res(task, MIX, D, 256, (const bf16_t*)(wts + W_POOL), 256, 256, nullptr, pool_scale, hmeta, HB, ssqm, lane); }
+                for (int ui = vcu; ui < NB * 128 + 1; ui += G) {
+                    const bool mq = ui >= NB * 128; const int b = mq ? 0 : (ui >> 7), t0 = mq ? 0 : NMETA + (ui & 127) * 64;
+                    pool::unit(lds, HB, dry ? r_hb : (bf16_t*)(ws + WS_HB2), hmeta, ssq, r_ssq, ssqm, r_mask, (const bf16_t*)(wts + W_POOL), norm_mix + (size_t)2 * D, pool_scale, b, t0, mq, threadIdx.x);
                 }
+                __syncthreads();
             }
         }
         if (MK_N_LAUNCHES == 1 && dry) xcd_barrier(bar);
```

Result: faster. 1.893 ms (-2.3%).
